# Kernel tuning notes

Measured on AMD Instinct MI355X. Metric: run time of the kernel, lower is better.

Reference implementation:

```python
"""One inference step (prompt group + sample group, same weights) of a hybrid decoder trunk.

Per layer (single mixer sub-layer, pre-norm, plain residual):
  xn = RMSNorm(x)
  [branch inputs | merge gates] = xn @ W_in              (one combined input projection)
  b0: gated DeltaNet (causal depthwise conv(4)+SiLU on q/k/v, L2-normed q/k, per-head
      decay g = -exp(A_log)*softplus(a+dt_bias), beta = sigmoid(b), delta rule computed in
      exact per-token-causal chunked (WY) form), gated RMSNorm * SiLU(z)
  b1: sliding-window (128) GQA, 16 q heads / 2 kv heads, learned per-head sinks in the
      softmax denominator, shared T5 relative-position bias (32 log buckets), * SiLU(gate)
  b2: cross-attention (4 heads) into 256 memory tokens, * SiLU(gate)
  h = x + ( sum_b sigmoid(G_b) * (o_b @ W_branch[b]) ) @ W_out
Final RMSNorm after the stack.

Inputs:
  x_prompt (BATCH, SEQ, D_MODEL), x_sample (DEC_BATCH, DEC_SEQ, D_MODEL)
  state_gdn (DEPTH, DEC_BATCH, GDN_H, GDN_DK, GDN_DV)
  state_gdn_conv (DEPTH, DEC_BATCH, CONV_W-1, GDN_CONV_CH)
  cache_swa_k, cache_swa_v (DEPTH, DEC_BATCH, min(WINDOW, PAST_LEN), SWA_KV, SWA_DH)
  cache_mem_k, cache_mem_v (DEPTH, DEC_BATCH, N_MEM, MEM_H, MEM_DH)
  mem_prompt (BATCH, N_MEM, D_MODEL), then the weights.
Returns the tuple:
  y_prompt (BATCH, SEQ, D_MODEL), y_sample (DEC_BATCH, DEC_SEQ, D_MODEL),
  gdn_state_p (DEPTH, BATCH, GDN_H, GDN_DK, GDN_DV),
  gdn_conv_p (DEPTH, BATCH, CONV_W-1, GDN_CONV_CH),
  swa_k_p, swa_v_p (DEPTH, BATCH, WINDOW, SWA_KV, SWA_DH),
  mem_k_p, mem_v_p (DEPTH, BATCH, N_MEM, MEM_H, MEM_DH),
  gdn_state_s (DEPTH, DEC_BATCH, GDN_H, GDN_DK, GDN_DV),
  gdn_conv_s (DEPTH, DEC_BATCH, CONV_W-1, GDN_CONV_CH),
  swa_k_s, swa_v_s (DEPTH, DEC_BATCH, min(WINDOW, PAST_LEN), SWA_KV, SWA_DH)
"""
import math, functools
import jax, jax.numpy as jnp
from jax import lax
import numpy as np

D_MODEL = 2048
BATCH = 2
SEQ = 8192
DEPTH = 1
DEC_BATCH = 128
DEC_SEQ = 4
PAST_LEN = 16384

N_BRANCH = 3
BR_W = 1024
GDN_H = 8
GDN_DK = 128
GDN_DV = 128
GDN_QK = GDN_H * GDN_DK
GDN_W = GDN_H * GDN_DV
GDN_CONV_CH = 2 * GDN_QK + GDN_W
CONV_W = 4
GDN_CHUNK = 64
SWA_H = 16
SWA_KV = 2
SWA_G = SWA_H // SWA_KV
SWA_DH = 64
SWA_QW = SWA_H * SWA_DH
SWA_KVW = SWA_KV * SWA_DH
WINDOW = 128
N_BUCKETS = 32
MAX_DISTANCE = 128
N_MEM = 256
MEM_H = 4
MEM_DH = 256
MEM_W = MEM_H * MEM_DH
NORM_EPS = 1e-6
IN_SIZES = (GDN_QK, GDN_QK, GDN_W, GDN_W, GDN_H, GDN_H,
            SWA_QW, SWA_KVW, SWA_KVW, SWA_QW,
            MEM_W, MEM_W,
            N_BRANCH * D_MODEL)
IN_COLS = sum(IN_SIZES)


def rmsnorm(x, w):
    xf = x.astype(jnp.float32)
    y = xf * lax.rsqrt(jnp.mean(xf * xf, axis=-1, keepdims=True) + NORM_EPS)
    return (y * w.astype(jnp.float32)).astype(x.dtype)


def l2norm(x):
    return x * lax.rsqrt(jnp.sum(x * x, axis=-1, keepdims=True) + NORM_EPS)


def t5_bucket(dist):
    n = jnp.maximum(dist, 0)
    max_exact = N_BUCKETS // 2
    nf = jnp.maximum(n, 1).astype(jnp.float32)
    large = max_exact + (jnp.log(nf / max_exact) / math.log(MAX_DISTANCE / max_exact)
                         * (N_BUCKETS - max_exact)).astype(jnp.int32)
    large = jnp.minimum(large, N_BUCKETS - 1)
    return jnp.where(n < max_exact, n, large)


def rel_bias_logits(dist, table):
    bias = table.astype(jnp.float32)[t5_bucket(dist)]
    return jnp.moveaxis(bias, -1, 0).reshape(SWA_KV, SWA_G, dist.shape[0], dist.shape[1])


def sink_softmax(logits, sink):
    m = jnp.maximum(jnp.max(logits, axis=-1, keepdims=True), sink)
    p = jnp.exp(logits - m)
    return p / (jnp.sum(p, axis=-1, keepdims=True) + jnp.exp(sink - m))


def causal_conv(x, prefix, w):
    L = x.shape[1]
    xp = jnp.concatenate([prefix.astype(x.dtype), x], axis=1)
    y = sum(xp[:, j:j + L] * w[j] for j in range(CONV_W))
    return y, xp[:, xp.shape[1] - (CONV_W - 1):]


def gated_delta_chunked(q, k, v, g, beta, s0):
    B, L, H, dk = q.shape
    dv = v.shape[-1]
    C = math.gcd(L, GDN_CHUNK)
    N = L // C

    def blocks(t):
        return jnp.moveaxis(t.reshape(B, N, C, H, -1), 3, 1)

    q, k, v = blocks(q), blocks(k), blocks(v)
    g = blocks(g[..., None])[..., 0]
    beta = blocks(beta[..., None])[..., 0]
    gc = jnp.cumsum(g, axis=-1)
    idx = jnp.arange(C)
    causal = idx[:, None] >= idx[None, :]
    decay = jnp.exp(jnp.where(causal, gc[..., :, None] - gc[..., None, :], -jnp.inf))
    k_beta = k * beta[..., None]
    a_strict = jnp.where(idx[:, None] > idx[None, :],
                         jnp.einsum('bhncd,bhnsd->bhncs', k_beta, k) * decay, 0.0)
    rhs = jnp.concatenate([v * beta[..., None], k_beta * jnp.exp(gc)[..., None]], axis=-1)
    sol = lax.linalg.triangular_solve(a_strict + jnp.eye(C, dtype=a_strict.dtype), rhs,
                                      left_side=True, lower=True, unit_diagonal=True)
    u, w = sol[..., :dv], sol[..., dv:]
    att = jnp.einsum('bhncd,bhnsd->bhncs', q, k) * decay
    q_dec = q * jnp.exp(gc)[..., None]
    k_tail = k * jnp.exp(gc[..., -1:] - gc)[..., None]
    g_tot = jnp.exp(gc[..., -1])

    def step(S, inp):
        qd, kt, uu, ww, aa, gt = inp
        v_new = uu - jnp.einsum('bhcd,bhde->bhce', ww, S)
        o = jnp.einsum('bhcd,bhde->bhce', qd, S) + jnp.einsum('bhcs,bhse->bhce', aa, v_new)
        S = S * gt[..., None, None] + jnp.einsum('bhcd,bhce->bhde', kt, v_new)
        return S, o

    xs = tuple(jnp.moveaxis(t, 2, 0) for t in (q_dec, k_tail, u, w, att, g_tot))
    s_fin, o = lax.scan(step, s0, xs)
    o = jnp.moveaxis(jnp.moveaxis(o, 0, 2), 1, 3).reshape(B, L, H, dv)
    return o, s_fin


def gdn_branch(gq, gk, gv, gz, gb, ga, conv_prefix, s0, conv_w, a_log, dt_bias, norm_w):
    B, L, _ = gq.shape
    qkv = jnp.concatenate([gq, gk, gv], axis=-1)
    conv, conv_new = causal_conv(qkv, conv_prefix, conv_w)
    conv = jax.nn.silu(conv.astype(jnp.float32))
    q = conv[..., :GDN_QK].reshape(B, L, GDN_H, GDN_DK)
    k = conv[..., GDN_QK:2 * GDN_QK].reshape(B, L, GDN_H, GDN_DK)
    v = conv[..., 2 * GDN_QK:].reshape(B, L, GDN_H, GDN_DV)
    q = l2norm(q) * (GDN_DK ** -0.5)
    k = l2norm(k)
    beta = jax.nn.sigmoid(gb.astype(jnp.float32))
    g = -jnp.exp(a_log.astype(jnp.float32)) * jax.nn.softplus(
        ga.astype(jnp.float32) + dt_bias.astype(jnp.float32))
    o, s_new = gated_delta_chunked(q, k, v, g, beta, s0.astype(jnp.float32))
    o = o * lax.rsqrt(jnp.mean(o * o, axis=-1, keepdims=True) + NORM_EPS) * norm_w.astype(jnp.float32)
    o = o * jax.nn.silu(gz.astype(jnp.float32).reshape(B, L, GDN_H, GDN_DV))
    return o.reshape(B, L, GDN_W).astype(gq.dtype), s_new.astype(s0.dtype), conv_new


def swa_prompt(q, k, v, sinks, table):
    B, L, _, _ = q.shape
    nb = L // WINDOW
    qb = q.reshape(B, nb, WINDOW, SWA_KV, SWA_G, SWA_DH)

    def with_prev(t):
        tb = t.reshape(B, nb, WINDOW, SWA_KV, SWA_DH)
        prev = jnp.pad(tb, ((0, 0), (1, 0), (0, 0), (0, 0), (0, 0)))[:, :-1]
        return jnp.concatenate([prev, tb], axis=2)

    kk, vv = with_prev(k), with_prev(v)
    qi = jnp.arange(WINDOW)[:, None] + WINDOW
    sj = jnp.arange(2 * WINDOW)[None, :]
    dist = qi - sj
    valid = (dist >= 0) & (dist < WINDOW)
    mask = valid[None] & ((jnp.arange(nb)[:, None, None] > 0) | (sj[None] >= WINDOW))
    logits = jnp.einsum('bnqkgd,bnskd->bnkgqs', qb, kk, preferred_element_type=jnp.float32)
    logits = logits * (SWA_DH ** -0.5) + rel_bias_logits(dist, table)
    logits = jnp.where(mask[None, :, None, None], logits, -jnp.inf)
    probs = sink_softmax(logits, sinks.astype(jnp.float32).reshape(SWA_KV, SWA_G, 1, 1))
    o = jnp.einsum('bnkgqs,bnskd->bnqkgd', probs.astype(v.dtype), vv)
    return o.reshape(B, L, SWA_QW), k[:, L - WINDOW:], v[:, L - WINDOW:]


def swa_sample(q, k, v, sinks, table, cache_k, cache_v):
    Bd, S, _, _ = q.shape
    Wb = cache_k.shape[1]
    kk = jnp.concatenate([cache_k.astype(k.dtype), k], axis=1)
    vv = jnp.concatenate([cache_v.astype(v.dtype), v], axis=1)
    dist = (Wb + jnp.arange(S))[:, None] - jnp.arange(Wb + S)[None, :]
    valid = (dist >= 0) & (dist < WINDOW)
    qg = q.reshape(Bd, S, SWA_KV, SWA_G, SWA_DH)
    logits = jnp.einsum('bqkgd,bskd->bkgqs', qg, kk, preferred_element_type=jnp.float32)
    logits = logits * (SWA_DH ** -0.5) + rel_bias_logits(dist, table)
    logits = jnp.where(valid, logits, -jnp.inf)
    probs = sink_softmax(logits, sinks.astype(jnp.float32).reshape(SWA_KV, SWA_G, 1, 1))
    o = jnp.einsum('bkgqs,bskd->bqkgd', probs.astype(v.dtype), vv)
    return o.reshape(Bd, S, SWA_QW), kk[:, S:], vv[:, S:]


def mem_kv(mem, norm_w, w_kv):
    B, M, _ = mem.shape
    kv = jnp.einsum('bmd,de->bme', rmsnorm(mem, norm_w), w_kv)
    return (kv[..., :MEM_W].reshape(B, M, MEM_H, MEM_DH),
            kv[..., MEM_W:].reshape(B, M, MEM_H, MEM_DH))


def mem_attend(q, mk, mv):
    B, L, _ = q.shape
    qh = q.reshape(B, L, MEM_H, MEM_DH)
    logits = jnp.einsum('blhd,bmhd->bhlm', qh, mk.astype(q.dtype),
                        preferred_element_type=jnp.float32) * (MEM_DH ** -0.5)
    probs = jax.nn.softmax(logits, axis=-1)
    o = jnp.einsum('bhlm,bmhd->blhd', probs.astype(q.dtype), mv.astype(q.dtype))
    return o.reshape(B, L, MEM_W)


def trunk_layer(x, conv_prefix, s0, swa_fn, mem_k, mem_v, norm_in, w_in, conv_w, a_log,
                dt_bias, gdn_norm, sinks, rel_table, w_branch, w_out):
    B, L, _ = x.shape
    xn = rmsnorm(x, norm_in)
    proj = jnp.einsum('bld,de->ble', xn, w_in)
    cuts = np.cumsum(IN_SIZES)[:-1].tolist()
    (gq, gk, gv, gz, gb, ga, sq, sk, sv, sz, mq, mz, mg) = jnp.split(proj, cuts, axis=-1)
    o_gdn, s_new, conv_new = gdn_branch(gq, gk, gv, gz, gb, ga, conv_prefix, s0,
                                        conv_w, a_log, dt_bias, gdn_norm)
    o_swa, k_win, v_win = swa_fn(sq.reshape(B, L, SWA_H, SWA_DH),
                                 sk.reshape(B, L, SWA_KV, SWA_DH),
                                 sv.reshape(B, L, SWA_KV, SWA_DH), sinks, rel_table)
    o_swa = o_swa * jax.nn.silu(sz)
    o_mem = mem_attend(mq, mem_k, mem_v) * jax.nn.silu(mz)
    gates = jax.nn.sigmoid(mg.astype(jnp.float32)).astype(x.dtype).reshape(B, L, N_BRANCH, D_MODEL)
    merged = sum(gates[:, :, n] * jnp.einsum('blc,cd->bld', o_n, w_branch[n])
                 for n, o_n in enumerate((o_gdn, o_swa, o_mem)))
    y = x + jnp.einsum('bld,de->ble', merged, w_out)
    return y, s_new, conv_new, k_win, v_win


def setup_inputs(seed: int = 0) -> dict:
    key = jax.random.key(seed)
    ks = jax.random.split(key, 24)
    f32 = jnp.float32

    def nrm(k, shape, scale):
        return jax.random.normal(k, shape, f32) * scale

    swa_buf = min(WINDOW, PAST_LEN)
    a_init = jax.random.uniform(ks[12], (DEPTH, GDN_H), f32, 1.0, 16.0)
    dt = jnp.exp(jax.random.uniform(ks[13], (DEPTH, GDN_H), f32, math.log(1e-3), math.log(1e-1)))
    return {
        'x_prompt': nrm(ks[0], (BATCH, SEQ, D_MODEL), 1.0),
        'x_sample': nrm(ks[1], (DEC_BATCH, DEC_SEQ, D_MODEL), 1.0),
        'state_gdn': nrm(ks[2], (DEPTH, DEC_BATCH, GDN_H, GDN_DK, GDN_DV), 0.3),
        'state_gdn_conv': nrm(ks[3], (DEPTH, DEC_BATCH, CONV_W - 1, GDN_CONV_CH), 1.0),
        'cache_swa_k': nrm(ks[4], (DEPTH, DEC_BATCH, swa_buf, SWA_KV, SWA_DH), 1.0),
        'cache_swa_v': nrm(ks[5], (DEPTH, DEC_BATCH, swa_buf, SWA_KV, SWA_DH), 1.0),
        'cache_mem_k': nrm(ks[6], (DEPTH, DEC_BATCH, N_MEM, MEM_H, MEM_DH), 1.0),
        'cache_mem_v': nrm(ks[7], (DEPTH, DEC_BATCH, N_MEM, MEM_H, MEM_DH), 1.0),
        'mem_prompt': nrm(ks[8], (BATCH, N_MEM, D_MODEL), 1.0),
        'norm_in': 1.0 + nrm(ks[9], (DEPTH, D_MODEL), 0.02),
        'w_in': nrm(ks[10], (DEPTH, D_MODEL, IN_COLS), D_MODEL ** -0.5),
        'gdn_conv_w': nrm(ks[11], (DEPTH, CONV_W, GDN_CONV_CH), CONV_W ** -0.5),
        'gdn_a_log': jnp.log(a_init),
        'gdn_dt_bias': dt + jnp.log(-jnp.expm1(-dt)),
        'gdn_norm': 1.0 + nrm(ks[14], (DEPTH, GDN_DV), 0.02),
        'swa_sinks': nrm(ks[15], (DEPTH, SWA_H), 0.5),
        'rel_bias': nrm(ks[16], (N_BUCKETS, SWA_H), 0.5),
        'norm_mem': 1.0 + nrm(ks[17], (DEPTH, D_MODEL), 0.02),
        'w_mem_kv': nrm(ks[18], (DEPTH, D_MODEL, 2 * MEM_W), D_MODEL ** -0.5),
        'w_branch': nrm(ks[19], (DEPTH, N_BRANCH, BR_W, D_MODEL), BR_W ** -0.5),
        'w_out': nrm(ks[20], (DEPTH, D_MODEL, D_MODEL), D_MODEL ** -0.5),
        'norm_f': 1.0 + nrm(ks[21], (D_MODEL,), 0.02),
    }


def reference(x_prompt, x_sample, state_gdn, state_gdn_conv, cache_swa_k, cache_swa_v,
              cache_mem_k, cache_mem_v, mem_prompt, norm_in, w_in, gdn_conv_w, gdn_a_log,
              gdn_dt_bias, gdn_norm, swa_sinks, rel_bias, norm_mem, w_mem_kv, w_branch,
              w_out, norm_f):
    hp, hs = x_prompt, x_sample
    B = x_prompt.shape[0]
    gdn_p, conv_p, swk_p, swv_p, mk_p, mv_p = [], [], [], [], [], []
    gdn_s, conv_s, swk_s, swv_s = [], [], [], []
    for l in range(DEPTH):
        weights = (norm_in[l], w_in[l], gdn_conv_w[l], gdn_a_log[l], gdn_dt_bias[l], gdn_norm[l],
                   swa_sinks[l], rel_bias, w_branch[l], w_out[l])
        mk, mv = mem_kv(mem_prompt, norm_mem[l], w_mem_kv[l])
        prefix0 = jnp.zeros((B, CONV_W - 1, GDN_CONV_CH), hp.dtype)
        s00 = jnp.zeros((B, GDN_H, GDN_DK, GDN_DV), hp.dtype)
        hp, s_new, c_new, k_new, v_new = trunk_layer(hp, prefix0, s00, swa_prompt, mk, mv, *weights)
        gdn_p.append(s_new); conv_p.append(c_new); swk_p.append(k_new); swv_p.append(v_new)
        mk_p.append(mk); mv_p.append(mv)
        swa_fn = functools.partial(swa_sample, cache_k=cache_swa_k[l], cache_v=cache_swa_v[l])
        hs, s_new, c_new, k_new, v_new = trunk_layer(hs, state_gdn_conv[l], state_gdn[l], swa_fn,
                                                     cache_mem_k[l], cache_mem_v[l], *weights)
        gdn_s.append(s_new); conv_s.append(c_new); swk_s.append(k_new); swv_s.append(v_new)
    y_prompt = rmsnorm(hp, norm_f)
    y_sample = rmsnorm(hs, norm_f)
    return (y_prompt, y_sample,
            jnp.stack(gdn_p), jnp.stack(conv_p), jnp.stack(swk_p), jnp.stack(swv_p),
            jnp.stack(mk_p), jnp.stack(mv_p),
            jnp.stack(gdn_s), jnp.stack(conv_s), jnp.stack(swk_s), jnp.stack(swv_s))
```

## Files before the change

### kernel.hip

```cpp
#include <hip/hip_runtime.h>
#include <hip/hip_cooperative_groups.h>
#include <cstdio>
#include <cstdint>
namespace cg = cooperative_groups;

#ifndef MK_N_LAUNCHES
#define MK_N_LAUNCHES 1
#endif

#define LAS __attribute__((address_space(3)))
typedef unsigned short bf16_t;
typedef short bf16x8 __attribute__((ext_vector_type(8)));
typedef float f32x4 __attribute__((ext_vector_type(4)));
typedef unsigned u32x4 __attribute__((ext_vector_type(4)));
typedef unsigned u32x2 __attribute__((ext_vector_type(2)));

constexpr int D = 2048, SEQ = 8192, MP = 2 * SEQ, MS = 512, M = MP + MS;
constexpr int IN_COLS = 14608;
constexpr int NIN = 58 * 256;
constexpr float EPS = 1e-6f;
__host__ __device__ __forceinline__ int win_src_col(int j) {
    if (j < 4096) return j;
    if (j < 5120) return 4112 + (j - 4096);
    if (j < 6144) return 5392 + (j - 5120);
    if (j < 7168) return 6416 + (j - 6144);
    if (j < 8192) return 7440 + (j - 7168);
    if (j < 14336) return 8464 + (j - 8192);
    if (j < 14592) return 5136 + (j - 14336);
    if (j < 14608) return 4096 + (j - 14592);
    return -1;
}
constexpr size_t O_YP = 0, O_YS = O_YP + (size_t)MP * D, O_GSP = O_YS + (size_t)MS * D, O_GCP = O_GSP + 2 * 8 * 128 * 128, O_SKP = O_GCP + 2 * 3 * 3072,
                 O_SVP = O_SKP + 2 * 128 * 128, O_MKP = O_SVP + 2 * 128 * 128, O_MVP = O_MKP + 512 * 1024, O_GSS = O_MVP + 512 * 1024,
                 O_GCS = O_GSS + (size_t)128 * 8 * 128 * 128, O_SKS = O_GCS + 128 * 3 * 3072, O_SVS = O_SKS + 128 * 128 * 128, O_END = O_SVS + 128 * 128 * 128;
static_assert(O_END == 58148864, "d_out map");
constexpr size_t al(size_t x) { return (x + 255) & ~(size_t)255; }
constexpr size_t WS_CTL = 0, WS_WB = 1u << 20, WS_WO = WS_WB + al((size_t)3 * 2048 * 1024 * 2), WS_WIN = WS_WO + al((size_t)2048 * 2048 * 2),
                 WS_WMKV = WS_WIN + al((size_t)NIN * 2048 * 2), WS_QKV = WS_WMKV + al((size_t)2048 * 2048 * 2), WS_GZ = WS_QKV + al((size_t)M * 3072 * 2),
                 WS_SQ = WS_GZ + al((size_t)M * 1024 * 2), WS_SZ = WS_SQ + al((size_t)M * 1024 * 2), WS_MQ = WS_SZ + al((size_t)M * 1024 * 2), WS_MZ = WS_MQ + al((size_t)M * 1024 * 2),
                 WS_SKV = WS_MZ + al((size_t)M * 1024 * 2), WS_GATES = WS_SKV + al((size_t)M * 256 * 2), WS_MEMN = WS_GATES + al((size_t)M * 6144 * 2),
                 WS_MEMKV = WS_MEMN + al((size_t)512 * 2048 * 2), WS_GAB = WS_MEMKV + al((size_t)512 * 2048 * 2), WS_ROWSS = WS_GAB + al((size_t)M * 16 * 4),
                 WS_G = WS_ROWSS + al((size_t)M * 4), WS_BETA = WS_G + al((size_t)M * 8 * 4), WS_BTAB = WS_BETA + al((size_t)M * 8 * 4), WS_END0 = WS_BTAB + al(16 * 128 * 4);
constexpr size_t WS_OG = WS_QKV, WS_OS = WS_OG + (size_t)M * 1024 * 2, WS_OM = WS_OS + (size_t)M * 1024 * 2, WS_MERGED = WS_SQ;
constexpr size_t WS_NEGW = WS_OG, WS_SN = WS_WIN, WS_OMS = WS_MEMN, WS_DELTA = WS_QKV;
constexpr size_t WS_UT = WS_END0, WS_ATT = WS_UT + al((size_t)2048 * 128 * 64 * 2), WS_GC = WS_ATT + al((size_t)2048 * 64 * 64 * 2), WS_DEC = WS_GC + al((size_t)MP * 8 * 4),
                 WS_GT = WS_DEC + al((size_t)2048 * 64 * 4), WS_MVT = WS_GT + al(2048 * 4), WS_VTS = WS_MVT + al((size_t)2 * 4 * 256 * 256 * 2), WS_SSQ = WS_VTS + al((size_t)2 * 2 * 64 * SEQ * 2 + 4096), WS_SSK = WS_SSQ + al((size_t)MP * 8 * 4), WS_END = WS_SSK + al((size_t)MP * 8 * 4);
constexpr size_t WS_PS = WS_UT, WS_YP = WS_UT + (size_t)3 * MS * 2048 * 2;
static_assert((size_t)3 * MS * 2048 * 2 + (size_t)4 * MS * 2048 * 4 <= (size_t)2048 * 128 * 64 * 2, "PS/YP fit in UT");
static_assert(WS_OM + (size_t)M * 1024 * 2 <= WS_GZ && WS_MERGED + (size_t)M * 2048 * 2 <= WS_MQ, "overlays");
static_assert((size_t)2048 * 64 * 128 * 2 <= (size_t)MP * 1024 * 2 && WS_SN + (size_t)2048 * 128 * 128 * 2 <= WS_QKV, "overlays 2");
static_assert(WS_END <= 670000000, "workspace budget");
constexpr size_t DO_XN = 0, DO_QN = 0, DO_KN = (size_t)M * 1024 * 2, DO_KT = 2 * (size_t)M * 1024 * 2, DO_VT = DO_KT + (size_t)2048 * 8192 * 2, DO_VNS = DO_VT + (size_t)2048 * 8192 * 2;
static_assert(DO_VNS + (size_t)512 * 1024 * 2 <= (size_t)M * D * 4, "y scratch");

constexpr int NWAVES = 8, NTHREADS = 512;
constexpr int LDS_CTL = 147456;
constexpr int LDS_BYTES = 147456 + 256;
constexpr int LDS_BT = 139264;

__device__ __forceinline__ float bf2f(unsigned v) { return __uint_as_float(v << 16); }
__device__ __forceinline__ unsigned f2bf(float f) { unsigned u = __float_as_uint(f); return (u + 0x7fffu + ((u >> 16) & 1u)) >> 16; }
__device__ __forceinline__ unsigned pk2(float lo, float hi) { return f2bf(lo) | (f2bf(hi) << 16); }
__device__ __forceinline__ float wave_sum(float v) {
#pragma unroll
    for (int o = 1; o < 64; o <<= 1) v += __shfl_xor(v, o);
    return v;
}
__device__ __forceinline__ float wave_max(float v) {
#pragma unroll
    for (int o = 1; o < 64; o <<= 1) v = fmaxf(v, __shfl_xor(v, o));
    return v;
}
__device__ __forceinline__ float sigmoidf_(float x) { return __builtin_amdgcn_rcpf(1.f + __expf(-x)); }
__device__ __forceinline__ float siluf_(float x) { return x * __builtin_amdgcn_rcpf(1.f + __expf(-x)); }
#define LDS_WAIT() asm volatile("s_waitcnt lgkmcnt(0)" ::: "memory")

namespace pg8 {
constexpr int BM = 256, BK = 64, HALF = 128, HTB = HALF * BK * 2, STAGE_BYTES = 8 * HTB, NXCD = 8, WGM = 8;
__host__ __device__ __forceinline__ int lds_byte(int r, int c) { const int st = (r >> 4) * 2 + (c >> 5), rr = r & 15, cc = c & 31, ob = rr * 64 + cc * 2; return st * 1024 + (ob ^ (((ob >> 9) & 1) << 5)); }
__host__ __device__ __forceinline__ void stage_rc(int b, int& R, int& C) { const int st = b / 1024, sb = b % 1024, swz = sb ^ (((sb >> 9) & 1) << 5); R = (st >> 1) * 16 + swz / 64; C = (st & 1) * 32 + (swz % 64) / 2; }
__host__ __device__ __forceinline__ int perm32(int rho) { const int n = rho >> 4, i = rho & 15; return 8 * (i >> 2) + 4 * n + (i & 3); }
struct Unit { int pm, pn, job; };
__device__ __forceinline__ void tile_of(int L, int nM, int nN, int& pm, int& pn) {
    const int nwg = nM * nN; int wgid = L;
    { const int q = nwg / NXCD, r = nwg % NXCD, xcd = wgid % NXCD, off = wgid / NXCD; wgid = (xcd < r ? xcd * (q + 1) : r * (q + 1) + (xcd - r) * q) + off; }
    const int nig = WGM * nN, gid = wgid / nig, fm = gid * WGM, gsz = (nM - fm) < WGM ? (nM - fm) : WGM;
    pm = fm + ((wgid % nig) % gsz); pn = (wgid % nig) / gsz;
}
__device__ __forceinline__ unsigned cvt_pk_bf16(float lo, float hi) { unsigned r; asm volatile("v_cvt_pk_bf16_f32 %0, %1, %2" : "=v"(r) : "v"(lo), "v"(hi)); return r; }

template <class Epi, class Sched, bool ALIGN_EPI = true>
__device__ __forceinline__ void gemm_phase(LAS unsigned char* lds, const int K, const Sched& S, const Epi& E) {
    const int tid = threadIdx.x, wid = __builtin_amdgcn_readfirstlane(tid >> 6), lane = tid & 63, wr = wid >> 2, wc = wid & 3, fr = lane & 15, fq = lane >> 4;
    unsigned voffA[2], voffB[2];
#pragma unroll
    for (int i = 0; i < 2; ++i) { int R, C; stage_rc(tid * 16 + i * 8192, R, C); const int Rb = ((R & ~31) + perm32(R & 31));
        voffA[i] = (unsigned)(R * K + C) * 2u; voffB[i] = (unsigned)(Rb * K + C) * 2u; }
    const size_t kstep = (size_t)(BK * 2);
    const size_t hstep = (size_t)HALF * K * 2;
    const unsigned ldsw = (unsigned)wid * 1024u;
    const int aoff = lds_byte(wr * 64 + fr, fq * 8), boff = lds_byte(wc * 32 + fr, fq * 8);
#define PG8_SA(b, h) (((b) * 2 + (h)) * HTB)
#define PG8_SB(b, h) ((4 + (b) * 2 + (h)) * HTB)
#define PG8_STAGE(bufoff, gbase, voff) do { _Pragma("unroll") for (int _i = 0; _i < 2; ++_i) \
        __builtin_amdgcn_global_load_lds((const unsigned*)((const char*)(gbase) + (voff)[_i]), (LAS unsigned*)(lds + (bufoff) + ldsw + _i * 8192), 16, 0, 0); } while (0)
#define PG8_LDA(dst, b, h) do { _Pragma("unroll") for (int m = 0; m < 4; ++m) _Pragma("unroll") for (int k = 0; k < 2; ++k) dst[m][k] = *(const LAS bf16x8*)(lds + PG8_SA(b, h) + aoff + m * 2048 + k * 1024); } while (0)
#define PG8_LDB(dst, b, h) do { _Pragma("unroll") for (int n = 0; n < 2; ++n) _Pragma("unroll") for (int k = 0; k < 2; ++k) dst[n][k] = *(const LAS bf16x8*)(lds + PG8_SB(b, h) + boff + n * 2048 + k * 1024); } while (0)
#define PG8_MMA(ai, bj, At, Bt) do { __builtin_amdgcn_s_setprio(1); _Pragma("unroll") for (int m = 0; m < 4; ++m) _Pragma("unroll") for (int n = 0; n < 2; ++n) _Pragma("unroll") for (int k = 0; k < 2; ++k) \
        acc[ai][bj][m][n] = __builtin_amdgcn_mfma_f32_16x16x32_bf16(Bt[n][k], At[m][k], acc[ai][bj][m][n], 0, 0, 0); __builtin_amdgcn_s_setprio(0); } while (0)
#define PG8_WAIT_V(n) asm volatile("s_waitcnt vmcnt(" #n ")" ::: "memory")
#define PG8_WAIT_L(n) asm volatile("s_waitcnt lgkmcnt(" #n ")" ::: "memory")
#define PG8_BAR __builtin_amdgcn_s_barrier()
#define PG8_SCHED __builtin_amdgcn_sched_barrier(0)
    Unit cur, nxt; int ui = 0;
    if (!S.next(0, cur)) return;
    f32x4 acc[2][2][4][2];
#pragma unroll
    for (int a = 0; a < 2; ++a)
#pragma unroll
        for (int b = 0; b < 2; ++b)
#pragma unroll
            for (int m = 0; m < 4; ++m)
#pragma unroll
                for (int n = 0; n < 2; ++n) acc[a][b][m][n] = (f32x4){0.f, 0.f, 0.f, 0.f};
    bf16x8 At[4][2], B0[2][2], B1[2][2];
    const char* cA; const char* cB; S.ptrs(cur, cA, cB);
    PG8_STAGE(PG8_SB(0, 0), cB, voffB); PG8_STAGE(PG8_SB(0, 1), cB + hstep, voffB); PG8_STAGE(PG8_SA(0, 0), cA, voffA); PG8_STAGE(PG8_SA(0, 1), cA + hstep, voffA);
    if (wr == 1) PG8_BAR;
    PG8_WAIT_V(2); PG8_BAR;
    PG8_STAGE(PG8_SB(1, 0), cB + kstep, voffB); PG8_STAGE(PG8_SA(1, 0), cA + kstep, voffA); PG8_STAGE(PG8_SB(1, 1), cB + hstep + kstep, voffB);
    PG8_WAIT_V(6); PG8_BAR;
    for (;;) {
        const bool has_next = S.next(ui + 1, nxt);
        const char* nA = cA; const char* nB = cB; if (has_next) S.ptrs(nxt, nA, nB);
        const int nt = S.ntiles(cur);
        for (int t = 0; t < nt; t += 2) {
            const bool last = (t == nt - 2);
            const char* a1 = cA + (size_t)(t + 1) * kstep;
            const char* a2 = last ? nA : cA + (size_t)(t + 2) * kstep; const char* b2 = last ? nB : cB + (size_t)(t + 2) * kstep;
            const char* a3 = a2 + kstep; const char* b3 = b2 + kstep;
            PG8_LDB(B0, 0, 0); PG8_LDB(B1, 0, 1); PG8_SCHED; PG8_LDA(At, 0, 0); PG8_STAGE(PG8_SA(1, 1), a1 + hstep, voffA);
            PG8_WAIT_V(8); PG8_WAIT_L(0); PG8_BAR; PG8_MMA(0, 0, At, B0); PG8_MMA(0, 1, At, B1); PG8_BAR; PG8_SCHED;
            PG8_LDA(At, 0, 1); PG8_STAGE(PG8_SB(0, 0), b2, voffB); PG8_STAGE(PG8_SB(0, 1), b2 + hstep, voffB); PG8_STAGE(PG8_SA(0, 0), a2, voffA);
            PG8_WAIT_V(8); PG8_WAIT_L(0); PG8_BAR; PG8_MMA(1, 0, At, B0); PG8_MMA(1, 1, At, B1); PG8_BAR; PG8_SCHED;
            PG8_LDB(B0, 1, 0); PG8_LDB(B1, 1, 1); PG8_SCHED; PG8_LDA(At, 1, 0); PG8_STAGE(PG8_SA(0, 1), a2 + hstep, voffA);
            PG8_WAIT_V(8); PG8_WAIT_L(0); PG8_BAR; PG8_MMA(0, 0, At, B0); PG8_MMA(0, 1, At, B1); PG8_BAR; PG8_SCHED;
            PG8_LDA(At, 1, 1); PG8_STAGE(PG8_SB(1, 0), b3, voffB); PG8_STAGE(PG8_SB(1, 1), b3 + hstep, voffB); PG8_STAGE(PG8_SA(1, 0), a3, voffA);
            PG8_WAIT_V(8); PG8_WAIT_L(0); PG8_BAR; PG8_MMA(1, 0, At, B0); PG8_MMA(1, 1, At, B1); PG8_BAR; PG8_SCHED;
        }
        if constexpr (ALIGN_EPI) { if (wr == 0) PG8_BAR; }
        E(acc, cur, wr, wc, fr, fq);
        if (!has_next) break;
#pragma unroll
        for (int a = 0; a < 2; ++a)
#pragma unroll
            for (int b = 0; b < 2; ++b)
#pragma unroll
                for (int m = 0; m < 4; ++m)
#pragma unroll
                    for (int n = 0; n < 2; ++n) acc[a][b][m][n] = (f32x4){0.f, 0.f, 0.f, 0.f};
        cur = nxt; cA = nA; cB = nB; ++ui;
        if constexpr (ALIGN_EPI) { if (wr == 1) PG8_BAR; }
    }
    PG8_WAIT_V(0);
    if constexpr (!ALIGN_EPI) { if (wr == 0) PG8_BAR; }
    PG8_BAR;
#undef PG8_SA
#undef PG8_SB
#undef PG8_STAGE
#undef PG8_LDA
#undef PG8_LDB
#undef PG8_MMA
#undef PG8_WAIT_V
#undef PG8_WAIT_L
#undef PG8_BAR
#undef PG8_SCHED
}
}

#define XB_TMO      128
#define XB_XCNT(j)  (256  + 64 * (j))
#define XB_XSUB(j)  (1280 + 64 * (j))
#define XB_XGEN(j)  (2304 + 64 * (j))
#define XB_TOP      3328
#define XB_TOPGEN   3392
#define XCD_BAR_WORDS 3456
#define XB_SPIN_CAP (1u << 20)
__device__ __forceinline__ unsigned xb_ld(unsigned* p)              { return __hip_atomic_load(p, __ATOMIC_RELAXED, __HIP_MEMORY_SCOPE_AGENT); }
__device__ __forceinline__ unsigned xb_add(unsigned* p, unsigned v) { return __hip_atomic_fetch_add(p, v, __ATOMIC_RELAXED, __HIP_MEMORY_SCOPE_AGENT); }
__device__ __forceinline__ unsigned xb_xcc_id() { return (unsigned)__builtin_amdgcn_s_getreg((3 << 11) | 20) & 0xFu; }
#define XB_SPIN(cond, bar) do { unsigned _sp = 0; while (cond) { __builtin_amdgcn_s_sleep(1); \
    if ((++_sp & 255u) == 0u) { if (xb_ld(&(bar)[XB_TMO])) break; if (_sp > XB_SPIN_CAP) { atomicAdd(&(bar)[XB_TMO], 1u); break; } } } } while (0)
struct XcdBarrier { unsigned* bar; unsigned x; volatile LAS unsigned* st; };
__device__ __forceinline__ XcdBarrier xcd_barrier_post(unsigned* bar, volatile LAS unsigned* st) {
    XcdBarrier b; b.bar = bar; b.x = xb_xcc_id(); b.st = st;
    if (threadIdx.x == 0) (void)xb_add(&bar[XB_XCNT(b.x)], 1u);
    return b;
}
__device__ __forceinline__ void xcd_barrier_complete(unsigned* bar, unsigned x, unsigned& nloc, unsigned& nx) {
    const unsigned G = gridDim.x * gridDim.y * gridDim.z;
    unsigned sum, cnt, mine, sp = 0u;
    for (;;) {
        sum = 0u; cnt = 0u; mine = 0u;
#pragma unroll
        for (unsigned j = 0; j < 16; ++j) { const unsigned c = xb_ld(&bar[XB_XCNT(j)]); sum += c; cnt += (c > 0u) ? 1u : 0u; mine = (j == x) ? c : mine; }
        if (sum == G) break;
        __builtin_amdgcn_s_sleep(1);
        if ((++sp & 255u) == 0u) { if (xb_ld(&bar[XB_TMO])) break; if (sp > XB_SPIN_CAP) { atomicAdd(&bar[XB_TMO], 1u); break; } }
    }
    nloc = mine > 0u ? mine : 1u; nx = cnt > 0u ? cnt : 1u;
}
__device__ __forceinline__ void xcd_barrier(const XcdBarrier& b) {
    asm volatile("s_waitcnt vmcnt(0)" ::: "memory");
    __syncthreads();
    if (threadIdx.x == 0) {
        unsigned* bar = b.bar;
        __builtin_amdgcn_s_waitcnt(0);
        unsigned nloc = b.st[0], nx = b.st[1];
        if (nloc == 0u) { xcd_barrier_complete(bar, b.x, nloc, nx); b.st[0] = nloc; b.st[1] = nx; }
        const unsigned old = xb_add(&bar[XB_XSUB(b.x)], 1u);
        const unsigned gen = old / nloc;
        if (old + 1u == (gen + 1u) * nloc) {
            __builtin_amdgcn_fence(__ATOMIC_RELEASE, "agent");
            asm volatile("s_waitcnt vmcnt(0)" ::: "memory");
            const unsigned og = xb_add(&bar[XB_TOP], 1u);
            const unsigned tg = og / nx;
            if (og + 1u == (tg + 1u) * nx) xb_add(&bar[XB_TOPGEN], 1u);
            else XB_SPIN(xb_ld(&bar[XB_TOPGEN]) == tg, bar);
            __builtin_amdgcn_fence(__ATOMIC_ACQUIRE, "agent");
            xb_add(&bar[XB_XGEN(b.x)], 1u);
            asm volatile("s_waitcnt vmcnt(0)" ::: "memory");
        } else {
            XB_SPIN(xb_ld(&bar[XB_XGEN(b.x)]) == gen, bar);
            __builtin_amdgcn_fence(__ATOMIC_ACQUIRE, "agent");
            asm volatile("s_waitcnt vmcnt(0)" ::: "memory");
        }
    }
    __syncthreads();
}

struct Args { const float* in[22]; float* out; unsigned char* ws; int ph_lo, ph_hi; };
enum { I_XP = 0, I_XS, I_SGDN, I_SCONV, I_CSK, I_CSV, I_CMK, I_CMV, I_MEMP, I_NORM_IN, I_WIN, I_CONVW, I_ALOG, I_DTB, I_GNORM, I_SINKS, I_RELB, I_NORM_MEM, I_WMKV, I_WBR, I_WOUT, I_NORMF };

struct Frame {
    LAS unsigned char* lds;
    int tid, lane, wave, G, bid;
    const float* const* in; float* out; unsigned char* ws;
};

template <bool WINMAP>
__device__ __forceinline__ void p0_transpose_item(const float* W, int K, int Nsrc, bf16_t* WT, LAS bf16_t* scr, int kb, int nb, int lane) {
    constexpr int TP = 130;
    const int k0 = 64 * kb, n0 = 128 * nb;
    const int dj = n0 + 4 * (lane & 31);
    const int sc = WINMAP ? win_src_col(dj) : dj;
    f32x4 v[32];
#pragma unroll
    for (int i = 0; i < 32; ++i) { const int kk = 2 * i + (lane >> 5); v[i] = sc >= 0 ? *(const f32x4*)(W + (size_t)(k0 + kk) * Nsrc + sc) : (f32x4){0.f, 0.f, 0.f, 0.f}; }
#pragma unroll
    for (int i = 0; i < 32; ++i) { const int kk = 2 * i + (lane >> 5); LAS unsigned* d = (LAS unsigned*)(scr + kk * TP + 4 * (lane & 31)); d[0] = pk2(v[i].x, v[i].y); d[1] = pk2(v[i].z, v[i].w); }
    LDS_WAIT(); asm volatile("" ::: "memory");
#pragma unroll 4
    for (int u = 0; u < 16; ++u) { const int e = lane + 64 * u, ch = e & 7, n = e >> 3; const LAS bf16_t* s = scr + (8 * ch) * TP + n;
        u32x4 o; o.x = (unsigned)s[0] | ((unsigned)s[TP] << 16); o.y = (unsigned)s[2 * TP] | ((unsigned)s[3 * TP] << 16);
        o.z = (unsigned)s[4 * TP] | ((unsigned)s[5 * TP] << 16); o.w = (unsigned)s[6 * TP] | ((unsigned)s[7 * TP] << 16);
        *(u32x4*)(WT + (size_t)(n0 + n) * K + k0 + 8 * ch) = o; }
    LDS_WAIT(); asm volatile("" ::: "memory");
}
__device__ __forceinline__ void rms_row_to_bf16(const float* xrow, const float* w, bf16_t* orow, int lane) {
    const f32x4* xr = (const f32x4*)xrow + lane; const f32x4* wr = (const f32x4*)w + lane;
    f32x4 v[8]; float s = 0.f;
#pragma unroll
    for (int j = 0; j < 8; ++j) { v[j] = xr[64 * j]; s += (v[j].x * v[j].x + v[j].y * v[j].y) + (v[j].z * v[j].z + v[j].w * v[j].w); }
    const float r = rsqrtf(wave_sum(s) * (1.f / D) + EPS);
    unsigned long long* o8 = (unsigned long long*)orow + lane;
#pragma unroll
    for (int j = 0; j < 8; ++j) { const f32x4 ww = wr[64 * j];
        o8[64 * j] = (unsigned long long)pk2(v[j].x * r * ww.x, v[j].y * r * ww.y) | ((unsigned long long)pk2(v[j].z * r * ww.z, v[j].w * r * ww.w) << 32); }
}
__device__ __forceinline__ int t5_bucket(int n) {
    if (n < 16) return n;
    int large = 16 + (int)(logf((float)n / 16.f) / 2.0794415416798357f * 16.f);
    return large < 31 ? large : 31;
}
__device__ __forceinline__ void p0_prologue(Frame& F) {
    LAS bf16_t* scr = (LAS bf16_t*)(F.lds + F.wave * 16896);
    const int gw = F.bid * NWAVES + F.wave, NGW = F.G * NWAVES;
    constexpr int I_IN = 32 * (NIN / 128), I_MKV = 32 * 16, I_BR = 16 * 16, I_OUT = 32 * 16;
    constexpr int NITEMS = I_IN + I_MKV + 3 * I_BR + I_OUT;
    bf16_t* WINT = (bf16_t*)(F.ws + WS_WIN); bf16_t* WMKVT = (bf16_t*)(F.ws + WS_WMKV); bf16_t* WBT = (bf16_t*)(F.ws + WS_WB); bf16_t* WOT = (bf16_t*)(F.ws + WS_WO);
    for (int it = gw; it < NITEMS; it += NGW) {
        int r = it;
        if (r < I_IN) { p0_transpose_item<true>(F.in[I_WIN], D, IN_COLS, WINT, scr, r / (NIN / 128), r % (NIN / 128), F.lane); continue; } r -= I_IN;
        if (r < I_MKV) { p0_transpose_item<false>(F.in[I_WMKV], D, 2048, WMKVT, scr, r / 16, r % 16, F.lane); continue; } r -= I_MKV;
        if (r < 3 * I_BR) { const int b = r / I_BR, q = r % I_BR; p0_transpose_item<false>(F.in[I_WBR] + (size_t)b * 1024 * 2048, 1024, 2048, WBT + (size_t)b * 2048 * 1024, scr, q / 16, q % 16, F.lane); continue; } r -= 3 * I_BR;
        p0_transpose_item<false>(F.in[I_WOUT], D, 2048, WOT, scr, r / 16, r % 16, F.lane);
    }
    bf16_t* XN = (bf16_t*)((unsigned char*)F.out + DO_XN); bf16_t* MEMN = (bf16_t*)(F.ws + WS_MEMN);
    for (int m = gw; m < M + 512; m += NGW) {
        if (m < MP) rms_row_to_bf16(F.in[I_XP] + (size_t)m * D, F.in[I_NORM_IN], XN + (size_t)m * D, F.lane);
        else if (m < M) rms_row_to_bf16(F.in[I_XS] + (size_t)(m - MP) * D, F.in[I_NORM_IN], XN + (size_t)m * D, F.lane);
        else rms_row_to_bf16(F.in[I_MEMP] + (size_t)(m - M) * D, F.in[I_NORM_MEM], MEMN + (size_t)(m - M) * D, F.lane);
    }
    float* BT = (float*)(F.ws + WS_BTAB);
    for (int i = F.bid * NTHREADS + F.tid; i < 16 * 128; i += F.G * NTHREADS) { const int h = i >> 7, dist = i & 127; BT[i] = F.in[I_RELB][t5_bucket(dist) * 16 + h]; }
}

struct SchedP1 {
    int G, c; const unsigned char* ws; const unsigned char* xn;
    __device__ __forceinline__ int ntiles(const pg8::Unit&) const { return D / 64; }
    static constexpr int NM = M / 256, NN = NIN / 256, NU0 = NM * NN, NU = NU0 + 16;
    __device__ __forceinline__ bool next(int i, pg8::Unit& u) const {
        const long L = (long)i * G + c; if (L >= NU) return false;
        if (L < NU0) { pg8::tile_of((int)L, NM, NN, u.pm, u.pn); u.job = 0; } else { const int q = (int)L - NU0; u.pm = q >> 3; u.pn = q & 7; u.job = 1; }
        return true;
    }
    __device__ __forceinline__ void ptrs(const pg8::Unit& u, const char*& A, const char*& B) const {
        const size_t tstep = (size_t)256 * D * 2;
        if (u.job == 0) { A = (const char*)xn + (size_t)u.pm * tstep; B = (const char*)ws + WS_WIN + (size_t)u.pn * tstep; }
        else { A = (const char*)ws + WS_MEMN + (size_t)u.pm * tstep; B = (const char*)ws + WS_WMKV + (size_t)u.pn * tstep; }
    }
};
struct EpiP1 {
    unsigned char* ws; float* out;
    __device__ __forceinline__ void operator()(const f32x4 (&acc)[2][2][4][2], const pg8::Unit& u, int wr, int wc, int fr, int fq) const {
        const int row0 = u.pm * 256 + wr * 64 + fr;
        const int cin = wc * 32 + 8 * fq;
        if (u.job == 1) {
            bf16_t* MK = (bf16_t*)(ws + WS_MEMKV);
#pragma unroll
            for (int ai = 0; ai < 2; ++ai)
#pragma unroll
                for (int m = 0; m < 4; ++m) { const int r = row0 + ai * 128 + m * 16;
#pragma unroll
                    for (int bj = 0; bj < 2; ++bj) { const int c = u.pn * 256 + bj * 128 + cin; const f32x4 v0 = acc[ai][bj][m][0], v1 = acc[ai][bj][m][1];
                        float* o = out + (c < 1024 ? O_MKP + (size_t)r * 1024 + c : O_MVP + (size_t)r * 1024 + (c - 1024));
                        *(f32x4*)o = v0; *(f32x4*)(o + 4) = v1;
                        u32x4 w; w.x = pg8::cvt_pk_bf16(v0[0], v0[1]); w.y = pg8::cvt_pk_bf16(v0[2], v0[3]); w.z = pg8::cvt_pk_bf16(v1[0], v1[1]); w.w = pg8::cvt_pk_bf16(v1[2], v1[3]);
                        *(u32x4*)(MK + (size_t)r * 2048 + c) = w;
                        if (c >= 1024) { bf16_t* MVT = (bf16_t*)(ws + WS_MVT) + ((size_t)((r >> 8) * 4 + ((c - 1024) >> 8)) * 256 + ((c - 1024) & 255)) * 256 + (r & 255);
                            MVT[0] = (bf16_t)(w.x & 0xffffu); MVT[256] = (bf16_t)(w.x >> 16); MVT[512] = (bf16_t)(w.y & 0xffffu); MVT[768] = (bf16_t)(w.y >> 16);
                            MVT[1024] = (bf16_t)(w.z & 0xffffu); MVT[1280] = (bf16_t)(w.z >> 16); MVT[1536] = (bf16_t)(w.w & 0xffffu); MVT[1792] = (bf16_t)(w.w >> 16); } } }
            return;
        }
        const int pn = u.pn;
        if (pn == 57) {
            if (wc == 0 && fq < 2) { float* GAB = (float*)(ws + WS_GAB);
#pragma unroll
                for (int ai = 0; ai < 2; ++ai)
#pragma unroll
                    for (int m = 0; m < 4; ++m) { const int r = row0 + ai * 128 + m * 16; float* o = GAB + (size_t)r * 16 + 8 * fq; *(f32x4*)o = acc[ai][0][m][0]; *(f32x4*)(o + 4) = acc[ai][0][m][1]; } }
            return;
        }
        bf16_t* base; int ld, ct, act = 0;
        if (pn < 12) { base = (bf16_t*)(ws + WS_QKV); ld = 3072; ct = pn; }
        else if (pn < 16) { base = (bf16_t*)(ws + WS_GZ); ld = 1024; ct = pn - 12; act = 1; }
        else if (pn < 20) { base = (bf16_t*)(ws + WS_SQ); ld = 1024; ct = pn - 16; }
        else if (pn < 24) { base = (bf16_t*)(ws + WS_SZ); ld = 1024; ct = pn - 20; act = 1; }
        else if (pn < 28) { base = (bf16_t*)(ws + WS_MQ); ld = 1024; ct = pn - 24; }
        else if (pn < 32) { base = (bf16_t*)(ws + WS_MZ); ld = 1024; ct = pn - 28; act = 1; }
        else if (pn < 56) { base = (bf16_t*)(ws + WS_GATES); ld = 6144; ct = pn - 32; act = 2; }
        else { base = (bf16_t*)(ws + WS_SKV); ld = 256; ct = 0; }
#pragma unroll
        for (int ai = 0; ai < 2; ++ai)
#pragma unroll
            for (int m = 0; m < 4; ++m) { bf16_t* rowp = base + (size_t)(row0 + ai * 128 + m * 16) * ld + ct * 256 + cin;
#pragma unroll
                for (int bj = 0; bj < 2; ++bj) { f32x4 v0 = acc[ai][bj][m][0], v1 = acc[ai][bj][m][1];
                    if (act == 1) {
#pragma unroll
                        for (int j = 0; j < 4; ++j) { v0[j] = siluf_(v0[j]); v1[j] = siluf_(v1[j]); } }
                    else if (act == 2) {
#pragma unroll
                        for (int j = 0; j < 4; ++j) { v0[j] = sigmoidf_(v0[j]); v1[j] = sigmoidf_(v1[j]); } }
                    u32x4 w; w.x = pg8::cvt_pk_bf16(v0[0], v0[1]); w.y = pg8::cvt_pk_bf16(v0[2], v0[3]); w.z = pg8::cvt_pk_bf16(v1[0], v1[1]); w.w = pg8::cvt_pk_bf16(v1[2], v1[3]);
                    *(u32x4*)(rowp + bj * 128) = w;
                    if (pn == 56 && bj == 1) { const int r = row0 + ai * 128 + m * 16;
                        if (r < MP) { bf16_t* vt = (bf16_t*)(ws + WS_VTS) + ((size_t)((r >> 13) * 2 + (cin >> 6)) * 64 + (cin & 63)) * SEQ + (r & (SEQ - 1));
                            vt[0] = (bf16_t)(w.x & 0xffffu); vt[SEQ] = (bf16_t)(w.x >> 16); vt[2 * SEQ] = (bf16_t)(w.y & 0xffffu); vt[3 * SEQ] = (bf16_t)(w.y >> 16);
                            vt[4 * SEQ] = (bf16_t)(w.z & 0xffffu); vt[5 * SEQ] = (bf16_t)(w.z >> 16); vt[6 * SEQ] = (bf16_t)(w.w & 0xffffu); vt[7 * SEQ] = (bf16_t)(w.w >> 16); } } } }
    }
};

__device__ __forceinline__ void gdn_gate_scalars(Frame& F, int r, int h) {
    const float* GAB = (const float*)(F.ws + WS_GAB); float* Gp = (float*)(F.ws + WS_G); float* Bp = (float*)(F.ws + WS_BETA);
    const float gb = GAB[(size_t)r * 16 + h], ga = GAB[(size_t)r * 16 + 8 + h];
    Bp[(size_t)r * 8 + h] = sigmoidf_(gb);
    const float xx = ga + F.in[I_DTB][h]; const float sp = xx > 20.f ? xx : log1pf(expf(xx));
    Gp[(size_t)r * 8 + h] = -expf(F.in[I_ALOG][h]) * sp;
}
__device__ __forceinline__ void conv_prompt_item(Frame& F, int item) {
    const int b = item >> 7, n = item & 127, row0 = b * SEQ + 64 * n, tid = F.tid;
    const bf16_t* QKV = (const bf16_t*)(F.ws + WS_QKV);
    bf16_t* QN = (bf16_t*)((unsigned char*)F.out + DO_QN); bf16_t* KN = (bf16_t*)((unsigned char*)F.out + DO_KN);
    bf16_t* KT = (bf16_t*)((unsigned char*)F.out + DO_KT); bf16_t* VT = (bf16_t*)((unsigned char*)F.out + DO_VT);
    const float* cw = F.in[I_CONVW];
    constexpr int SP = 136;
    LAS bf16_t* slab = (LAS bf16_t*)F.lds;
    { const int tok = tid >> 3, h = tid & 7; gdn_gate_scalars(F, row0 + tok, h); }
    const int t0 = tid >> 4, cg = (tid & 15) * 8;
    LAS float* cwl = (LAS float*)(F.lds + 32768);
    for (int i = tid; i < 4 * 3072 / 4; i += NTHREADS) ((LAS f32x4*)cwl)[i] = ((const f32x4*)cw)[i];
    __syncthreads();
    struct Slab { u32x4 x[2][4]; };
#define CONV_LOAD(S_, sl_) do { const int ch_ = ((sl_) >> 3) * 1024 + ((sl_) & 7) * 128 + cg; \
        _Pragma("unroll") for (int p = 0; p < 2; ++p) _Pragma("unroll") for (int j = 0; j < 4; ++j) { const int tk = t0 + 32 * p - 3 + j; \
            S_.x[p][j] = (64 * n + tk >= 0) ? *(const u32x4*)(QKV + (size_t)(row0 + tk) * 3072 + ch_) : (u32x4){0u, 0u, 0u, 0u}; } \
        } while (0)
#define CONV_SLAB(S_, sl_) do { const int part = (sl_) >> 3, h = (sl_) & 7; f32x4 wq[4][2]; \
        _Pragma("unroll") for (int j = 0; j < 4; ++j) { wq[j][0] = *(const LAS f32x4*)(cwl + j * 3072 + part * 1024 + h * 128 + cg); wq[j][1] = *(const LAS f32x4*)(cwl + j * 3072 + part * 1024 + h * 128 + cg + 4); } \
        _Pragma("unroll") for (int p = 0; p < 2; ++p) { \
            const int tok = t0 + 32 * p, r = row0 + tok; \
            float a[8]; \
            _Pragma("unroll") for (int e = 0; e < 8; ++e) a[e] = 0.f; \
            _Pragma("unroll") for (int j = 0; j < 4; ++j) { const u32x4 v = S_.x[p][j]; \
                a[0] += bf2f(v.x & 0xffffu) * wq[j][0][0]; a[1] += bf2f(v.x >> 16) * wq[j][0][1]; a[2] += bf2f(v.y & 0xffffu) * wq[j][0][2]; a[3] += bf2f(v.y >> 16) * wq[j][0][3]; \
                a[4] += bf2f(v.z & 0xffffu) * wq[j][1][0]; a[5] += bf2f(v.z >> 16) * wq[j][1][1]; a[6] += bf2f(v.w & 0xffffu) * wq[j][1][2]; a[7] += bf2f(v.w >> 16) * wq[j][1][3]; } \
            _Pragma("unroll") for (int e = 0; e < 8; ++e) a[e] = siluf_(a[e]); \
            if (part < 2) { float ss = ((a[0] * a[0] + a[1] * a[1]) + (a[2] * a[2] + a[3] * a[3])) + ((a[4] * a[4] + a[5] * a[5]) + (a[6] * a[6] + a[7] * a[7])); \
                ss += __shfl_xor(ss, 1); ss += __shfl_xor(ss, 2); ss += __shfl_xor(ss, 4); ss += __shfl_xor(ss, 8); \
                if (cg == 0) ((float*)(F.ws + (part == 0 ? WS_SSQ : WS_SSK)))[(size_t)(row0 + t0 + 32 * p) * 8 + h] = ss; } \
            u32x4 o4; o4.x = pk2(a[0], a[1]); o4.y = pk2(a[2], a[3]); o4.z = pk2(a[4], a[5]); o4.w = pk2(a[6], a[7]); \
            const size_t o = (size_t)r * 1024 + h * 128 + cg; \
            if (part == 0) *(u32x4*)(QN + o) = o4; \
            else { if (part == 1) *(u32x4*)(KN + o) = o4; *(LAS u32x4*)(slab + tok * SP + cg) = o4; } \
            if (n == 127 && tok >= 61) { const u32x4 raw = S_.x[p][3]; float* cdst = F.out + O_GCP + ((size_t)b * 3 + (tok - 61)) * 3072 + part * 1024 + h * 128 + cg; \
                *(f32x4*)cdst = (f32x4){bf2f(raw.x & 0xffffu), bf2f(raw.x >> 16), bf2f(raw.y & 0xffffu), bf2f(raw.y >> 16)}; \
                *(f32x4*)(cdst + 4) = (f32x4){bf2f(raw.z & 0xffffu), bf2f(raw.z >> 16), bf2f(raw.w & 0xffffu), bf2f(raw.w >> 16)}; } \
        } \
        if (part > 0) { \
            __syncthreads(); \
            bf16_t* dst = (part == 1 ? KT : VT) + (size_t)((b * 8 + h) * 128 + n) * 8192; \
            _Pragma("unroll") for (int u = 0; u < 2; ++u) { const int e = tid + 512 * u, chn = 16 * (e >> 7) + (e & 15), tg = 4 * ((e >> 6) & 1) + ((e >> 4) & 3); const LAS bf16_t* s = slab + (8 * tg) * SP + chn; \
                u32x4 o4; o4.x = (unsigned)s[0] | ((unsigned)s[SP] << 16); o4.y = (unsigned)s[2 * SP] | ((unsigned)s[3 * SP] << 16); \
                o4.z = (unsigned)s[4 * SP] | ((unsigned)s[5 * SP] << 16); o4.w = (unsigned)s[6 * SP] | ((unsigned)s[7 * SP] << 16); \
                *(u32x4*)(dst + e * 8) = o4; } \
            __syncthreads(); \
        } } while (0)
    Slab s0, s1, s2;
    CONV_LOAD(s0, 0); CONV_LOAD(s1, 1);
#pragma unroll 1
    for (int sl = 0; sl < 24; sl += 3) {
        CONV_LOAD(s2, sl + 2); CONV_SLAB(s0, sl);
        if (sl + 3 < 24) CONV_LOAD(s0, sl + 3); CONV_SLAB(s1, sl + 1);
        if (sl + 4 < 24) CONV_LOAD(s1, sl + 4); CONV_SLAB(s2, sl + 2);
    }
#undef CONV_LOAD
#undef CONV_SLAB
}
__device__ __forceinline__ void conv_sample_items(Frame& F) {
    const int gw = F.bid * NWAVES + F.wave, NGW = F.G * NWAVES, lane = F.lane;
    const bf16_t* QKV = (const bf16_t*)(F.ws + WS_QKV);
    bf16_t* QN = (bf16_t*)((unsigned char*)F.out + DO_QN); bf16_t* KN = (bf16_t*)((unsigned char*)F.out + DO_KN); bf16_t* VNS = (bf16_t*)((unsigned char*)F.out + DO_VNS);
    const float* cw = F.in[I_CONVW];
    for (int it = gw; it < 128 * 8; it += NGW) {
        const int bd = it >> 3, h = it & 7;
        float xr[3][7][2], wv[3][4][2];
#pragma unroll
        for (int part = 0; part < 3; ++part) { const int ch = part * 1024 + h * 128 + 2 * lane;
#pragma unroll
            for (int i = 0; i < 3; ++i) { const float2 p2 = *(const float2*)(F.in[I_SCONV] + ((size_t)bd * 3 + i) * 3072 + ch); xr[part][i][0] = p2.x; xr[part][i][1] = p2.y; }
#pragma unroll
            for (int i = 0; i < 4; ++i) { const unsigned v = *(const unsigned*)(QKV + (size_t)(MP + bd * 4 + i) * 3072 + ch); xr[part][3 + i][0] = bf2f(v & 0xffffu); xr[part][3 + i][1] = bf2f(v >> 16); }
#pragma unroll
            for (int j = 0; j < 4; ++j) { const float2 w2 = *(const float2*)(cw + j * 3072 + ch); wv[part][j][0] = w2.x; wv[part][j][1] = w2.y; } }
#pragma unroll
        for (int s = 0; s < 4; ++s) {
            const int r = MP + bd * 4 + s;
            float y[3][2];
#pragma unroll
            for (int part = 0; part < 3; ++part) { float a0 = 0.f, a1 = 0.f;
#pragma unroll
                for (int j = 0; j < 4; ++j) { a0 += xr[part][s + j][0] * wv[part][j][0]; a1 += xr[part][s + j][1] * wv[part][j][1]; }
                y[part][0] = siluf_(a0); y[part][1] = siluf_(a1); }
            const float sq = wave_sum(y[0][0] * y[0][0] + y[0][1] * y[0][1]), sk = wave_sum(y[1][0] * y[1][0] + y[1][1] * y[1][1]);
            const float rq = rsqrtf(sq + EPS) * 0.08838834764831845f, rk = rsqrtf(sk + EPS);
            const size_t o = (size_t)r * 1024 + h * 128 + 2 * lane;
            *(unsigned*)(QN + o) = pk2(y[0][0] * rq, y[0][1] * rq);
            *(unsigned*)(KN + o) = pk2(y[1][0] * rk, y[1][1] * rk);
            *(unsigned*)(VNS + (size_t)(r - MP) * 1024 + h * 128 + 2 * lane) = pk2(y[2][0], y[2][1]);
            if (lane == 0) gdn_gate_scalars(F, r, h);
            if (s >= 1) { float* cdst = F.out + O_GCS + ((size_t)bd * 3 + (s - 1)) * 3072;
#pragma unroll
                for (int part = 0; part < 3; ++part) { const int ch = part * 1024 + h * 128 + 2 * lane; *(float2*)(cdst + ch) = make_float2(xr[part][3 + s][0], xr[part][3 + s][1]); } }
        }
    }
}
__device__ __forceinline__ void p2_conv(Frame& F) {
    for (int it = F.bid; it < 256; it += F.G) conv_prompt_item(F, it);
    conv_sample_items(F);
}

__device__ __forceinline__ f32x4 mfma16(bf16x8 a, bf16x8 b, f32x4 c) { return __builtin_amdgcn_mfma_f32_16x16x32_bf16(a, b, c, 0, 0, 0); }
__device__ __forceinline__ u32x2 pack4(f32x4 v) { u32x2 r; r.x = pk2(v[0], v[1]); r.y = pk2(v[2], v[3]); return r; }
__device__ __forceinline__ void prep_item(Frame& F, int item) {
    const int b = item >> 7, n = item & 127, row0 = b * SEQ + 64 * n, lane = F.lane, h = F.wave, c = lane & 15, q = lane >> 4;
    const int ci = (b * 8 + h) * 128 + n;
    const bf16_t* QN = (const bf16_t*)((const unsigned char*)F.out + DO_QN); const bf16_t* KN = (const bf16_t*)((const unsigned char*)F.out + DO_KN);
    const bf16_t* KT = (const bf16_t*)((const unsigned char*)F.out + DO_KT) + (size_t)ci * 8192; const bf16_t* VT = (const bf16_t*)((const unsigned char*)F.out + DO_VT) + (size_t)ci * 8192;
    bf16_t* NEGW = (bf16_t*)(F.ws + WS_NEGW) + (size_t)ci * 8192; bf16_t* UT = (bf16_t*)(F.ws + WS_UT) + (size_t)ci * 8192; bf16_t* ATT = (bf16_t*)(F.ws + WS_ATT) + (size_t)ci * 4096;
    const float* Gp = (const float*)(F.ws + WS_G); const float* Bp = (const float*)(F.ws + WS_BETA);
    float* GC = (float*)(F.ws + WS_GC); float* DEC = (float*)(F.ws + WS_DEC); float* GT = (float*)(F.ws + WS_GT);
    LAS float* Als = (LAS float*)(F.lds + h * 18432);
    LAS float* gcs = Als + 4096; LAS float* bes = gcs + 64;
    float gc = Gp[(size_t)(row0 + lane) * 8 + h];
#pragma unroll
    for (int o = 1; o < 64; o <<= 1) { const float x = __shfl_up(gc, o); if (lane >= o) gc += x; }
    const float beta = Bp[(size_t)(row0 + lane) * 8 + h];
    const float gl = __shfl(gc, 63);
    const float sk = ((const float*)(F.ws + WS_SSK))[(size_t)(row0 + lane) * 8 + h], sq = ((const float*)(F.ws + WS_SSQ))[(size_t)(row0 + lane) * 8 + h];
    const float rk = rsqrtf(sk + EPS), rq = rsqrtf(sq + EPS) * 0.08838834764831845f;
    LAS float* rks = bes + 64; LAS float* rqs = rks + 64;
    gcs[lane] = gc; bes[lane] = beta; rks[lane] = rk; rqs[lane] = rq;
    GC[(size_t)(row0 + lane) * 8 + h] = __expf(gc) * rq; DEC[(size_t)ci * 64 + lane] = __expf(gl - gc) * rk; if (lane == 0) GT[ci] = __expf(gl);
    LDS_WAIT(); asm volatile("" ::: "memory");
    bf16x8 kf[4][4];
#pragma unroll
    for (int mt = 0; mt < 4; ++mt)
#pragma unroll
        for (int s = 0; s < 4; ++s) { const size_t o = (size_t)(row0 + 16 * mt + c) * 1024 + h * 128 + 32 * s + 8 * q; kf[mt][s] = *(const bf16x8*)(KN + o); }
#pragma unroll
    for (int mi = 0; mi < 4; ++mi) {
        const int ii = 16 * mi + c; const float gci = gcs[ii], bi = bes[ii] * rks[ii], rqi = rqs[ii];
        const bf16_t* qrow_p = QN + (size_t)(row0 + ii) * 1024 + h * 128 + 8 * q;
#pragma unroll
        for (int nj = 0; nj < 4; ++nj) {
            u32x2 av; av.x = 0u; av.y = 0u;
            if (nj <= mi) {
                f32x4 dk = {0.f, 0.f, 0.f, 0.f}, dq = {0.f, 0.f, 0.f, 0.f};
#pragma unroll
                for (int s = 0; s < 4; ++s) { dk = mfma16(kf[nj][s], kf[mi][s], dk); dq = mfma16(kf[nj][s], *(const bf16x8*)(qrow_p + 32 * s), dq); }
                const f32x4 gj = *(const LAS f32x4*)(gcs + 16 * nj + 4 * q), rkj = *(const LAS f32x4*)(rks + 16 * nj + 4 * q);
                f32x4 a, at;
#pragma unroll
                for (int r = 0; r < 4; ++r) { const int jj = 16 * nj + 4 * q + r; const float e = __expf(gci - gj[r]);
                    a[r] = (ii > jj) ? bi * rkj[r] * dk[r] * e : 0.f; at[r] = (ii >= jj) ? rqi * rkj[r] * dq[r] * e : 0.f; }
                *(LAS f32x4*)(Als + ii * 64 + 16 * nj + 4 * q) = a;
                av = pack4(at);
            }
            *(u32x2*)(ATT + ((mi * 2 + (nj >> 1)) * 64 + (2 * (nj & 1) + (q >> 1)) * 16 + c) * 8 + 4 * (q & 1)) = av;
        }
    }
    LDS_WAIT();
    float t[64];
#pragma unroll
    for (int i = 0; i < 64; ++i) {
        float acc = (lane == i) ? 1.f : 0.f;
#pragma unroll
        for (int m4 = 0; m4 < i; m4 += 4) { const f32x4 a = *(const LAS f32x4*)(Als + i * 64 + m4);
            acc -= a[0] * t[m4]; if (m4 + 1 < i) acc -= a[1] * t[m4 + 1]; if (m4 + 2 < i) acc -= a[2] * t[m4 + 2]; if (m4 + 3 < i) acc -= a[3] * t[m4 + 3]; }
        t[i] = acc;
    }
    LAS bf16_t* T1 = (LAS bf16_t*)Als; LAS bf16_t* T2 = T1 + 64 * 72;
    const float s1 = beta, s2 = -beta * __expf(gc) * rk;
    LDS_WAIT();
#pragma unroll
    for (int i = 0; i < 64; ++i) { T1[i * 72 + lane] = (bf16_t)f2bf(t[i] * s1); T2[i * 72 + lane] = (bf16_t)f2bf(t[i] * s2); }
    LDS_WAIT();
    bf16x8 t1f[4][2], t2f[4][2];
#pragma unroll
    for (int it = 0; it < 4; ++it)
#pragma unroll
        for (int s = 0; s < 2; ++s) { t1f[it][s] = *(const LAS bf16x8*)(T1 + (16 * it + c) * 72 + 32 * s + 8 * q); t2f[it][s] = *(const LAS bf16x8*)(T2 + (16 * it + c) * 72 + 32 * s + 8 * q); }
#pragma unroll 2
    for (int dt = 0; dt < 8; ++dt) {
        bf16x8 vb[2], ka[2];
#pragma unroll
        for (int s = 0; s < 2; ++s) { vb[s] = *(const bf16x8*)(VT + ((dt * 2 + s) * 64 + lane) * 8); ka[s] = *(const bf16x8*)(KT + ((dt * 2 + s) * 64 + lane) * 8); }
#pragma unroll
        for (int it = 0; it < 4; ++it) {
            f32x4 du = {0.f, 0.f, 0.f, 0.f}, dw = {0.f, 0.f, 0.f, 0.f};
            du = mfma16(t1f[it][0], vb[0], du); dw = mfma16(ka[0], t2f[it][0], dw);
            if (it >= 2) { du = mfma16(t1f[it][1], vb[1], du); dw = mfma16(ka[1], t2f[it][1], dw); }
            *(u32x2*)(UT + ((dt * 2 + (it >> 1)) * 64 + (2 * (it & 1) + (q >> 1)) * 16 + c) * 8 + 4 * (q & 1)) = pack4(du);
            *(u32x2*)(NEGW + ((it * 4 + (dt >> 1)) * 64 + (2 * (dt & 1) + (q >> 1)) * 16 + c) * 8 + 4 * (q & 1)) = pack4(dw);
        }
    }
    LDS_WAIT();
}
__device__ __forceinline__ void p2_prep(Frame& F) { for (int it = F.bid; it < 256; it += F.G) { prep_item(F, it); __syncthreads(); } }

__device__ __forceinline__ void scan_item(Frame& F, int bh, int sl) {
    const int lane = F.lane, w = F.wave, c = lane & 15, q = lane >> 4, dvs = 16 * sl;
    const bf16_t* KT = (const bf16_t*)((const unsigned char*)F.out + DO_KT); const bf16_t* NEGW = (const bf16_t*)(F.ws + WS_NEGW);
    bf16_t* UT = (bf16_t*)(F.ws + WS_UT); bf16_t* SN = (bf16_t*)(F.ws + WS_SN);
    const float* DEC = (const float*)(F.ws + WS_DEC); const float* GT = (const float*)(F.ws + WS_GT);
    LAS bf16_t* SS = (LAS bf16_t*)F.lds;
    LAS bf16_t* VS = SS + 16 * 136;
    LAS bf16_t* VU = VS + 16 * 72;
    f32x4 Sacc = {0.f, 0.f, 0.f, 0.f};
    for (int e = F.tid; e < 16 * 136 / 2; e += NTHREADS) ((LAS unsigned*)SS)[e] = 0u;
    struct Ops { bf16x8 wf[4], kf[2]; u32x2 u2; f32x4 dec4; float gt; };
#define SCAN_LOAD(o, n_) do { const size_t ci__ = (size_t)bh * 128 + ((n_) < 128 ? (n_) : 127); \
        _Pragma("unroll") for (int s = 0; s < 2; ++s) o.kf[s] = *(const bf16x8*)(KT + ci__ * 8192 + ((w * 2 + s) * 64 + lane) * 8); \
        o.gt = GT[ci__]; \
        if (w < 4) { _Pragma("unroll") for (int s = 0; s < 4; ++s) o.wf[s] = *(const bf16x8*)(NEGW + ci__ * 8192 + ((w * 4 + s) * 64 + lane) * 8); \
            o.u2 = *(const u32x2*)(UT + ci__ * 8192 + ((sl * 2 + (w >> 1)) * 64 + (2 * (w & 1) + (q >> 1)) * 16 + c) * 8 + 4 * (q & 1)); o.dec4 = *(const f32x4*)(DEC + ci__ * 64 + 16 * w + 4 * q); } } while (0)
#define SCAN_STEP(o, n_) do { const size_t ci = (size_t)bh * 128 + (n_); \
        if (w < 4) { \
            f32x4 v = {bf2f(o.u2.x & 0xffffu), bf2f(o.u2.x >> 16), bf2f(o.u2.y & 0xffffu), bf2f(o.u2.y >> 16)}; \
            _Pragma("unroll") for (int s = 0; s < 4; ++s) { const bf16x8 sf = *(const LAS bf16x8*)(SS + c * 136 + 32 * s + 8 * q); v = mfma16(o.wf[s], sf, v); } \
            *(LAS u32x2*)(VU + c * 72 + 16 * w + 4 * q) = pack4(v); \
            const f32x4 vd = v * o.dec4; \
            *(LAS u32x2*)(VS + c * 72 + 16 * w + 4 * q) = pack4(vd); \
        } else if (w == 4) {   \
            _Pragma("unroll") for (int u = 0; u < 4; ++u) {   \
                *(u32x4*)(SN + ci * 16384 + ((sl * 4 + u) * 64 + lane) * 8) = *(const LAS u32x4*)(SS + c * 136 + 32 * u + 8 * q); } \
        } \
        asm volatile("s_waitcnt lgkmcnt(0)" ::: "memory"); __builtin_amdgcn_s_barrier(); asm volatile("" ::: "memory"); \
        Sacc = Sacc * o.gt; \
        _Pragma("unroll") for (int s = 0; s < 2; ++s) { const bf16x8 vf = *(const LAS bf16x8*)(VS + c * 72 + 32 * s + 8 * q); Sacc = mfma16(o.kf[s], vf, Sacc); } \
        if (w == 5) {   \
            _Pragma("unroll") for (int u = 0; u < 2; ++u) { \
                *(u32x4*)(UT + ci * 8192 + ((sl * 2 + u) * 64 + lane) * 8) = *(const LAS u32x4*)(VU + c * 72 + 32 * u + 8 * q); } } \
        { const u32x2 sp = pack4(Sacc); *(LAS u32x2*)(SS + c * 136 + 16 * w + 4 * q) = sp; } \
        asm volatile("s_waitcnt lgkmcnt(0)" ::: "memory"); __builtin_amdgcn_s_barrier(); asm volatile("" ::: "memory"); } while (0)
    Ops o0, o1, o2, o3;
    SCAN_LOAD(o0, 0); SCAN_LOAD(o1, 1); SCAN_LOAD(o2, 2);
    asm volatile("s_waitcnt lgkmcnt(0)" ::: "memory"); __builtin_amdgcn_s_barrier(); asm volatile("" ::: "memory");
#pragma unroll 1
    for (int n0 = 0; n0 < 128; n0 += 4) {
        SCAN_LOAD(o3, n0 + 3); SCAN_STEP(o0, n0);
        SCAN_LOAD(o0, n0 + 4); SCAN_STEP(o1, n0 + 1);
        SCAN_LOAD(o1, n0 + 5); SCAN_STEP(o2, n0 + 2);
        SCAN_LOAD(o2, n0 + 6); SCAN_STEP(o3, n0 + 3);
    }
#undef SCAN_LOAD
#undef SCAN_STEP
    float* so = F.out + O_GSP + (size_t)bh * 16384;
#pragma unroll
    for (int r = 0; r < 4; ++r) so[(size_t)(16 * w + 4 * q + r) * 128 + dvs + c] = Sacc[r];
}

__device__ __forceinline__ void gdn_out_item(Frame& F, int item) {
    const int b = item >> 7, n = item & 127, row0 = b * SEQ + 64 * n, lane = F.lane, h = F.wave, c = lane & 15, q = lane >> 4;
    const size_t ci = (size_t)(b * 8 + h) * 128 + n;
    const bf16_t* QN = (const bf16_t*)((const unsigned char*)F.out + DO_QN);
    const bf16_t* SN = (const bf16_t*)(F.ws + WS_SN) + ci * 16384; const bf16_t* VNT = (const bf16_t*)(F.ws + WS_UT) + ci * 8192; const bf16_t* ATT = (const bf16_t*)(F.ws + WS_ATT) + ci * 4096;
    const float* GC = (const float*)(F.ws + WS_GC); const bf16_t* GZ = (const bf16_t*)(F.ws + WS_GZ); bf16_t* OG = (bf16_t*)(F.ws + WS_OG); const float* gn = F.in[I_GNORM];
    LAS bf16_t* ol = (LAS bf16_t*)(F.lds + h * 18432);
    bf16x8 qf[4][4], af[4][2]; float egc[4], ss[4];
#pragma unroll
    for (int it = 0; it < 4; ++it) { const int i = 16 * it + c; const size_t r = (size_t)row0 + i;
#pragma unroll
        for (int s = 0; s < 4; ++s) qf[it][s] = *(const bf16x8*)(QN + r * 1024 + h * 128 + 32 * s + 8 * q);
#pragma unroll
        for (int s = 0; s < 2; ++s) af[it][s] = *(const bf16x8*)(ATT + ((it * 2 + s) * 64 + lane) * 8);
        egc[it] = GC[r * 8 + h]; ss[it] = 0.f; }
#pragma unroll 1
    for (int dt = 0; dt < 8; ++dt) {
        bf16x8 sf[4], vf[2];
#pragma unroll
        for (int s = 0; s < 4; ++s) sf[s] = *(const bf16x8*)(SN + ((dt * 4 + s) * 64 + lane) * 8);
#pragma unroll
        for (int s = 0; s < 2; ++s) vf[s] = *(const bf16x8*)(VNT + ((dt * 2 + s) * 64 + lane) * 8);
#pragma unroll
        for (int it = 0; it < 4; ++it) {
            f32x4 a = {0.f, 0.f, 0.f, 0.f};
#pragma unroll
            for (int s = 0; s < 4; ++s) a = mfma16(sf[s], qf[it][s], a);
            a = a * egc[it];
#pragma unroll
            for (int s = 0; s < 2; ++s) a = mfma16(vf[s], af[it][s], a);
            ss[it] += (a[0] * a[0] + a[1] * a[1]) + (a[2] * a[2] + a[3] * a[3]);
            *(LAS u32x2*)(ol + (16 * it + c) * 136 + 16 * dt + 4 * q) = pack4(a);
        }
    }
    float rs[4];
#pragma unroll
    for (int it = 0; it < 4; ++it) { float s = ss[it]; s += __shfl_xor(s, 16); s += __shfl_xor(s, 32); rs[it] = rsqrtf(s * (1.f / 128.f) + EPS); }
    LDS_WAIT();
#pragma unroll
    for (int it = 0; it < 4; ++it)
#pragma unroll
        for (int dt = 0; dt < 8; ++dt) { const size_t o = ((size_t)row0 + 16 * it + c) * 1024 + h * 128 + 16 * dt + 4 * q; const u32x2 z = *(const u32x2*)(GZ + o); const f32x4 g4 = *(const f32x4*)(gn + 16 * dt + 4 * q);
            const u32x2 pv = *(const LAS u32x2*)(ol + (16 * it + c) * 136 + 16 * dt + 4 * q); f32x4 v;
            v[0] = bf2f(pv.x & 0xffffu) * rs[it] * g4[0] * bf2f(z.x & 0xffffu); v[1] = bf2f(pv.x >> 16) * rs[it] * g4[1] * bf2f(z.x >> 16);
            v[2] = bf2f(pv.y & 0xffffu) * rs[it] * g4[2] * bf2f(z.y & 0xffffu); v[3] = bf2f(pv.y >> 16) * rs[it] * g4[3] * bf2f(z.y >> 16);
            *(u32x2*)(OG + o) = pack4(v); }
    LDS_WAIT();
}

__device__ __forceinline__ void gdn_seq_item(Frame& F, int row0, int L, int h, const float* S0, float* Sout, bf16_t* OG) {
    const bf16_t* QN = (const bf16_t*)((unsigned char*)F.out + DO_QN); const bf16_t* KN = (const bf16_t*)((unsigned char*)F.out + DO_KN); const bf16_t* VNS = (const bf16_t*)((unsigned char*)F.out + DO_VNS);
    const float* Gp = (const float*)(F.ws + WS_G); const float* Bp = (const float*)(F.ws + WS_BETA);
    const int tid = F.tid, dvc = tid & 127, dkq = tid >> 7;
    constexpr int TB = 32;
    LAS float* sq = (LAS float*)F.lds;
    LAS float* sk = sq + TB * 128;
    LAS float* sv = sk + TB * 128;
    LAS float* sg = sv + TB * 128;
    LAS float* red = sg + 2 * TB;
    LAS float* redqk = red + 2 * 2 * 4 * 128;
    float S[32];
#pragma unroll
    for (int i = 0; i < 32; ++i) S[i] = S0 ? S0[(size_t)(32 * dkq + i) * 128 + dvc] : 0.f;
    int buf = 0;
    for (int t0 = 0; t0 < L; t0 += TB) {
        const int nb = (L - t0) < TB ? (L - t0) : TB;
        __syncthreads();
        for (int e = tid; e < nb * 128; e += NTHREADS) { const int tt = e >> 7, c = e & 127; const size_t o = (size_t)(row0 + t0 + tt) * 1024 + h * 128 + c;
            sq[e] = bf2f(QN[o]); sk[e] = bf2f(KN[o]); sv[e] = bf2f(VNS[o - (size_t)MP * 1024]); }
        if (tid < nb) { sg[tid] = expf(Gp[(size_t)(row0 + t0 + tid) * 8 + h]); sg[TB + tid] = Bp[(size_t)(row0 + t0 + tid) * 8 + h]; }
        __syncthreads();
        for (int tt = 0; tt < nb; ++tt) {
            const LAS float* kq = sk + tt * 128 + 32 * dkq; const LAS float* qq = sq + tt * 128 + 32 * dkq;
            float pk = 0.f, pq = 0.f, pqk = 0.f;
#pragma unroll
            for (int i = 0; i < 32; ++i) { const float kk = kq[i], qv = qq[i]; pk += kk * S[i]; pq += qv * S[i]; pqk += qv * kk; }
            LAS float* rb = red + buf * 1024;
            rb[dkq * 128 + dvc] = pk; rb[512 + dkq * 128 + dvc] = pq; if (dvc == 0) redqk[buf * 4 + dkq] = pqk;
            __syncthreads();
            const float kS = (rb[dvc] + rb[128 + dvc]) + (rb[256 + dvc] + rb[384 + dvc]);
            const float qS = (rb[512 + dvc] + rb[640 + dvc]) + (rb[768 + dvc] + rb[896 + dvc]);
            const float qk = (redqk[buf * 4] + redqk[buf * 4 + 1]) + (redqk[buf * 4 + 2] + redqk[buf * 4 + 3]);
            const float e = sg[tt], beta = sg[TB + tt];
            const float vnew = beta * (sv[tt * 128 + dvc] - e * kS);
            const float o = e * qS + qk * vnew;
#pragma unroll
            for (int i = 0; i < 32; ++i) S[i] = e * S[i] + kq[i] * vnew;
            if (dkq == 0) OG[(size_t)(row0 + t0 + tt) * 1024 + h * 128 + dvc] = (bf16_t)f2bf(o);
            buf ^= 1;
        }
    }
#pragma unroll
    for (int i = 0; i < 32; ++i) Sout[(size_t)(32 * dkq + i) * 128 + dvc] = S[i];
    __syncthreads();
}
__device__ __forceinline__ void p2_gdn_sample(Frame& F, int wk, int nwk, int lo, int hi) {
    bf16_t* OG = (bf16_t*)(F.ws + WS_OG);
    for (int q = lo + wk; q < hi; q += nwk) { const int bd = q >> 3, h = q & 7; gdn_seq_item(F, MP + bd * 4, 4, h, F.in[I_SGDN] + (size_t)q * 16384, F.out + O_GSS + (size_t)q * 16384, OG); }
}
__device__ __forceinline__ void p2_gdn_norm_sample(Frame& F) {
    const int gw = F.bid * NWAVES + F.wave, NGW = F.G * NWAVES, lane = F.lane;
    bf16_t* OG = (bf16_t*)(F.ws + WS_OG); const bf16_t* GZ = (const bf16_t*)(F.ws + WS_GZ); const float* gn = F.in[I_GNORM];
    for (int it = gw; it < MS * 8; it += NGW) {
        const size_t o = (size_t)(MP + (it >> 3)) * 1024 + (it & 7) * 128 + 2 * lane;
        const unsigned v = *(const unsigned*)(OG + o), z = *(const unsigned*)(GZ + o);
        const float a = bf2f(v & 0xffffu), b = bf2f(v >> 16);
        const float r = rsqrtf(wave_sum(a * a + b * b) * (1.f / 128.f) + EPS);
        *(unsigned*)(OG + o) = pk2(a * r * gn[2 * lane] * bf2f(z & 0xffffu), b * r * gn[2 * lane + 1] * bf2f(z >> 16));
    }
}

__device__ __forceinline__ void swa_wave_item(Frame& F, bool sample, int bidx, int t, int kv) {
    const int lane = F.lane;
    LAS float* qs = (LAS float*)(F.lds + F.wave * 8192);
    LAS float* ps = qs + 512;
    const bf16_t* SQ = (const bf16_t*)(F.ws + WS_SQ); const bf16_t* SKV = (const bf16_t*)(F.ws + WS_SKV); const bf16_t* SZ = (const bf16_t*)(F.ws + WS_SZ);
    const float* BT = (const float*)(F.ws + WS_BTAB);
    const int row = sample ? MP + bidx * 4 + t : bidx * SEQ + t;
    const int qpos = sample ? 128 + t : t;
    for (int e = lane; e < 512; e += 64) qs[e] = bf2f(SQ[(size_t)row * 1024 + kv * 512 + e]);
    LDS_WAIT();
#pragma unroll 1
    for (int u = 0; u < 2; ++u) {
        const int j = lane + 64 * u; const int kp = qpos - j;
        float kr[64];
        const bool valid = kp >= 0;
        if (valid) {
            if (sample && kp < 128) { const float* p = F.in[I_CSK] + (((size_t)bidx * 128 + kp) * 2 + kv) * 64;
#pragma unroll
                for (int d = 0; d < 64; d += 4) { const f32x4 v = *(const f32x4*)(p + d); kr[d] = v.x; kr[d + 1] = v.y; kr[d + 2] = v.z; kr[d + 3] = v.w; } }
            else { const int krow = sample ? MP + bidx * 4 + (kp - 128) : bidx * SEQ + kp; const bf16_t* p = SKV + (size_t)krow * 256 + kv * 64;
#pragma unroll
                for (int d = 0; d < 64; d += 8) { const u32x4 v = *(const u32x4*)(p + d);
                    kr[d] = bf2f(v.x & 0xffffu); kr[d + 1] = bf2f(v.x >> 16); kr[d + 2] = bf2f(v.y & 0xffffu); kr[d + 3] = bf2f(v.y >> 16);
                    kr[d + 4] = bf2f(v.z & 0xffffu); kr[d + 5] = bf2f(v.z >> 16); kr[d + 6] = bf2f(v.w & 0xffffu); kr[d + 7] = bf2f(v.w >> 16); } }
        } else {
#pragma unroll
            for (int d = 0; d < 64; ++d) kr[d] = 0.f;
        }
#pragma unroll 1
        for (int g = 0; g < 8; ++g) { float a = 0.f;
#pragma unroll
            for (int d = 0; d < 64; d += 4) { const f32x4 qv = *(const LAS f32x4*)(qs + g * 64 + d); a += kr[d] * qv.x + kr[d + 1] * qv.y + kr[d + 2] * qv.z + kr[d + 3] * qv.w; }
            ps[g * 128 + j] = valid ? a * 0.125f + BT[(kv * 8 + g) * 128 + j] : -INFINITY; }
    }
    LDS_WAIT();
    float inv[8];
#pragma unroll
    for (int g = 0; g < 8; ++g) {
        const float sink = F.in[I_SINKS][kv * 8 + g];
        const float l0 = ps[g * 128 + lane], l1 = ps[g * 128 + 64 + lane];
        const float mx = fmaxf(wave_max(fmaxf(l0, l1)), sink);
        const float p0 = __expf(l0 - mx), p1 = __expf(l1 - mx);
        const float den = wave_sum(p0 + p1) + __expf(sink - mx);
        inv[g] = 1.f / den;
        ps[g * 128 + lane] = p0; ps[g * 128 + 64 + lane] = p1;
    }
    LDS_WAIT();
    float o[8];
#pragma unroll
    for (int g = 0; g < 8; ++g) o[g] = 0.f;
#pragma unroll 1
    for (int j0 = 0; j0 < 128; j0 += 8) {
        float vv[8];
#pragma unroll
        for (int u = 0; u < 8; ++u) { int kp = qpos - (j0 + u); kp = kp < 0 ? 0 : kp;
            if (sample && kp < 128) vv[u] = F.in[I_CSV][(((size_t)bidx * 128 + kp) * 2 + kv) * 64 + lane];
            else { const int krow = sample ? MP + bidx * 4 + (kp - 128) : bidx * SEQ + kp; vv[u] = bf2f(SKV[(size_t)krow * 256 + 128 + kv * 64 + lane]); } }
#pragma unroll
        for (int u = 0; u < 8; ++u)
#pragma unroll
            for (int g = 0; g < 8; ++g) o[g] += ps[g * 128 + j0 + u] * vv[u];
    }
    bf16_t* OS = (bf16_t*)(F.ws + WS_OS);
#pragma unroll
    for (int g = 0; g < 8; ++g) { const size_t oo = (size_t)row * 1024 + (kv * 8 + g) * 64 + lane; OS[oo] = (bf16_t)f2bf(o[g] * inv[g] * bf2f(SZ[oo])); }
    LDS_WAIT();
}
__device__ __forceinline__ bf16x8 cat8(u32x2 a, u32x2 b) { u32x4 t; t.x = a.x; t.y = a.y; t.z = b.x; t.w = b.y; return __builtin_bit_cast(bf16x8, t); }
__device__ __forceinline__ void mem_mfma_item(Frame& F, int b, int h, int qt) {
    const int lane = F.lane, c = lane & 15, q = lane >> 4;
    const bf16_t* Kp = (const bf16_t*)(F.ws + WS_MEMKV) + (size_t)(b * 256) * 2048 + h * 256;
    const bf16_t* VTp = (const bf16_t*)(F.ws + WS_MVT) + (size_t)((b * 4 + h) * 256) * 256;
    const bf16_t* MQ = (const bf16_t*)(F.ws + WS_MQ); const bf16_t* MZ = (const bf16_t*)(F.ws + WS_MZ); bf16_t* OM = (bf16_t*)(F.ws + WS_OM);
    const size_t qrow = (size_t)b * SEQ + 16 * qt + c;
    bf16x8 qf[8];
#pragma unroll
    for (int s = 0; s < 8; ++s) qf[s] = *(const bf16x8*)(MQ + qrow * 1024 + h * 256 + 32 * s + 8 * q);
    f32x4 sacc[16];
#pragma unroll
    for (int mt = 0; mt < 16; ++mt) { f32x4 a = {0.f, 0.f, 0.f, 0.f};
#pragma unroll
        for (int s = 0; s < 8; ++s) a = mfma16(*(const bf16x8*)(Kp + (size_t)(16 * mt + c) * 2048 + 32 * s + 8 * q), qf[s], a);
        sacc[mt] = a; }
    float mx = -INFINITY;
#pragma unroll
    for (int mt = 0; mt < 16; ++mt) mx = fmaxf(mx, fmaxf(fmaxf(sacc[mt][0], sacc[mt][1]), fmaxf(sacc[mt][2], sacc[mt][3])));
    mx = fmaxf(mx, __shfl_xor(mx, 16)); mx = fmaxf(mx, __shfl_xor(mx, 32));
    float sum = 0.f; const float sc = 0.0625f * 1.4426950408889634f;
#pragma unroll
    for (int mt = 0; mt < 16; ++mt)
#pragma unroll
        for (int r = 0; r < 4; ++r) { const float p = exp2f((sacc[mt][r] - mx) * sc); sacc[mt][r] = p; sum += p; }
    sum += __shfl_xor(sum, 16); sum += __shfl_xor(sum, 32);
    const float inv = 1.f / sum;
    bf16x8 pf[8];
#pragma unroll
    for (int ks = 0; ks < 8; ++ks) pf[ks] = cat8(pack4(sacc[2 * ks]), pack4(sacc[2 * ks + 1]));
#pragma unroll 4
    for (int dt = 0; dt < 16; ++dt) { f32x4 o = {0.f, 0.f, 0.f, 0.f};
#pragma unroll
        for (int ks = 0; ks < 8; ++ks) { const bf16_t* vp = VTp + (size_t)(16 * dt + c) * 256 + 32 * ks + 4 * q;
            o = mfma16(cat8(*(const u32x2*)vp, *(const u32x2*)(vp + 16)), pf[ks], o); }
        const size_t oo = qrow * 1024 + h * 256 + 16 * dt + 4 * q; const u32x2 z = *(const u32x2*)(MZ + oo);
        o[0] *= inv * bf2f(z.x & 0xffffu); o[1] *= inv * bf2f(z.x >> 16); o[2] *= inv * bf2f(z.y & 0xffffu); o[3] *= inv * bf2f(z.y >> 16);
        *(u32x2*)(OM + oo) = pack4(o); }
}
__device__ __forceinline__ void swa_mfma_item(Frame& F, int b, int h, int a) {
    const int lane = F.lane, c = lane & 15, q = lane >> 4, kv = h >> 3;
    const bf16_t* SQ = (const bf16_t*)(F.ws + WS_SQ); const bf16_t* SKV = (const bf16_t*)(F.ws + WS_SKV); const bf16_t* SZ = (const bf16_t*)(F.ws + WS_SZ); bf16_t* OS = (bf16_t*)(F.ws + WS_OS);
    const bf16_t* VTp = (const bf16_t*)(F.ws + WS_VTS) + (size_t)((b * 2 + kv) * 64) * SEQ;
    const LAS float* BTl = (const LAS float*)(F.lds + LDS_BT) + h * 128;
    const size_t qrow = (size_t)b * SEQ + 16 * a + c;
    bf16x8 qf[2];
#pragma unroll
    for (int s = 0; s < 2; ++s) qf[s] = *(const bf16x8*)(SQ + qrow * 1024 + h * 64 + 32 * s + 8 * q);
    f32x4 p[10];
    const float sink = F.in[I_SINKS][h];
    float mx = sink;
#pragma unroll
    for (int u = 0; u < 9; ++u) {
        const int kbase = 16 * (a - 8 + u);
        f32x4 d = {0.f, 0.f, 0.f, 0.f};
        if (kbase >= 0) {
#pragma unroll
            for (int s = 0; s < 2; ++s) d = mfma16(*(const bf16x8*)(SKV + ((size_t)b * SEQ + kbase + c) * 256 + kv * 64 + 32 * s + 8 * q), qf[s], d);
        }
#pragma unroll
        for (int r = 0; r < 4; ++r) { const int dist = (16 * a + c) - (kbase + 4 * q + r); const bool valid = kbase >= 0 && dist >= 0 && dist < 128;
            const float l = valid ? d[r] * 0.125f + BTl[dist & 127] : -INFINITY; d[r] = l; mx = fmaxf(mx, l); }
        p[u] = d;
    }
    mx = fmaxf(mx, __shfl_xor(mx, 16)); mx = fmaxf(mx, __shfl_xor(mx, 32));
    float sum = 0.f;
#pragma unroll
    for (int u = 0; u < 9; ++u)
#pragma unroll
        for (int r = 0; r < 4; ++r) { const float e = __expf(p[u][r] - mx); p[u][r] = e; sum += e; }
    p[9] = (f32x4){0.f, 0.f, 0.f, 0.f};
    sum += __shfl_xor(sum, 16); sum += __shfl_xor(sum, 32);
    const float inv = 1.f / (sum + __expf(sink - mx));
    bf16x8 pf[5];
#pragma unroll
    for (int ks = 0; ks < 5; ++ks) pf[ks] = cat8(pack4(p[2 * ks]), pack4(p[2 * ks + 1]));
#pragma unroll
    for (int dt = 0; dt < 4; ++dt) { f32x4 o = {0.f, 0.f, 0.f, 0.f};
#pragma unroll
        for (int ks = 0; ks < 5; ++ks) { int m0 = 16 * (a - 8 + 2 * ks) + 4 * q, m1 = m0 + 16;
            m0 = m0 < 0 ? 0 : m0; m1 = m1 < 0 ? 0 : (m1 > SEQ - 4 ? SEQ - 4 : m1);
            const bf16_t* vp = VTp + (size_t)(16 * dt + c) * SEQ;
            o = mfma16(cat8(*(const u32x2*)(vp + m0), *(const u32x2*)(vp + m1)), pf[ks], o); }
        const size_t oo = qrow * 1024 + h * 64 + 16 * dt + 4 * q; const u32x2 z = *(const u32x2*)(SZ + oo);
        o[0] *= inv * bf2f(z.x & 0xffffu); o[1] *= inv * bf2f(z.x >> 16); o[2] *= inv * bf2f(z.y & 0xffffu); o[3] *= inv * bf2f(z.y >> 16);
        *(u32x2*)(OS + oo) = pack4(o); }
}
__device__ __forceinline__ void swa_wg_item(Frame& F, int b, int kv, int qb) {
    int lane_ = F.lane, tid_ = F.tid; asm volatile("" : "+v"(lane_), "+v"(tid_));
    const int lane = lane_, c = lane & 15, q = lane >> 4, tid = tid_, h = kv * 8 + F.wave;
    const bf16_t* SQ = (const bf16_t*)(F.ws + WS_SQ); const bf16_t* SKV = (const bf16_t*)(F.ws + WS_SKV); const bf16_t* SZ = (const bf16_t*)(F.ws + WS_SZ); bf16_t* OS = (bf16_t*)(F.ws + WS_OS);
    const bf16_t* VTg = (const bf16_t*)(F.ws + WS_VTS) + (size_t)((b * 2 + kv) * 64) * SEQ;
    LAS unsigned char* Kl = F.lds; LAS unsigned char* Vl = F.lds + 32768;
    const LAS float* BTl = (const LAS float*)(F.lds + LDS_BT) + h * 128;
    const int kstart = 128 * (qb - 1);
    __syncthreads();
    {   u32x4 kr[4], vr[4];
#pragma unroll
        for (int u = 0; u < 4; ++u) { const int p = tid + 512 * u, key = p >> 3, ch = p & 7;
            kr[u] = (kstart + key >= 0) ? *(const u32x4*)(SKV + ((size_t)b * SEQ + kstart + key) * 256 + kv * 64 + ch * 8) : (u32x4){0u, 0u, 0u, 0u};
            const int d = p >> 5, c16 = p & 31;
            vr[u] = (kstart + c16 * 8 >= 0) ? *(const u32x4*)(VTg + (size_t)d * SEQ + kstart + c16 * 8) : (u32x4){0u, 0u, 0u, 0u}; }
#pragma unroll
        for (int u = 0; u < 4; ++u) { const int p = tid + 512 * u, key = p >> 3, ch = p & 7;
            *(LAS u32x4*)(Kl + key * 128 + ((ch ^ ((key >> 1) & 7)) << 4)) = kr[u];
            const int d = p >> 5, c16 = p & 31;
            *(LAS u32x4*)(Vl + d * 512 + (((2 * c16) ^ (2 * (d & 15))) << 3)) = vr[u]; } }
    __syncthreads();
    const float L2E = 1.4426950408889634f;
    const float sink = F.in[I_SINKS][h] * L2E;
    float bias[9][4];
#pragma unroll
    for (int u = 0; u < 9; ++u)
#pragma unroll
        for (int r = 0; r < 4; ++r) { const int dist = 128 - 16 * u + c - 4 * q - r; bias[u][r] = (dist >= 0 && dist < 128) ? BTl[dist & 127] * L2E : -INFINITY; }
    bf16x8 qfa[8][2];
#pragma unroll
    for (int ap = 0; ap < 8; ++ap)
#pragma unroll
        for (int s = 0; s < 2; ++s) qfa[ap][s] = *(const bf16x8*)(SQ + ((size_t)b * SEQ + 128 * qb + 16 * ap + c) * 1024 + h * 64 + 32 * s + 8 * q);
#pragma unroll
    for (int ap = 0; ap < 8; ++ap) {
        const size_t qrow = (size_t)b * SEQ + 128 * qb + 16 * ap + c;
        bf16x8 qf[2]; qf[0] = qfa[ap][0]; qf[1] = qfa[ap][1];
        LAS bf16_t* ow = (LAS bf16_t*)(F.lds + 65536 + F.wave * 2304);
        u32x4 zz[2];
#pragma unroll
        for (int u = 0; u < 2; ++u) { const int p = lane + 64 * u; zz[u] = *(const u32x4*)(SZ + ((size_t)b * SEQ + 128 * qb + 16 * ap + (p >> 3)) * 1024 + h * 64 + (p & 7) * 8); }
        f32x4 p[10]; float mx = sink;
#pragma unroll
        for (int u = 0; u < 9; ++u) {
            const int wt = ap + u, row = 16 * wt + c;
            f32x4 d = {0.f, 0.f, 0.f, 0.f};
#pragma unroll
            for (int s = 0; s < 2; ++s) d = mfma16(*(const LAS bf16x8*)(Kl + row * 128 + (((4 * s + q) ^ ((row >> 1) & 7)) << 4)), qf[s], d);
            const float tmask = ((qb > 0) || (wt >= 8)) ? 0.f : -INFINITY;
#pragma unroll
            for (int r = 0; r < 4; ++r) { const float l = d[r] * (0.125f * L2E) + (bias[u][r] + tmask); d[r] = l; mx = fmaxf(mx, l); }
            p[u] = d;
        }
        mx = fmaxf(mx, __shfl_xor(mx, 16)); mx = fmaxf(mx, __shfl_xor(mx, 32));
        float sum = 0.f;
#pragma unroll
        for (int u = 0; u < 9; ++u)
#pragma unroll
            for (int r = 0; r < 4; ++r) { const float e = exp2f(p[u][r] - mx); p[u][r] = e; sum += e; }
        p[9] = (f32x4){0.f, 0.f, 0.f, 0.f};
        sum += __shfl_xor(sum, 16); sum += __shfl_xor(sum, 32);
        const float inv = 1.f / (sum + exp2f(sink - mx));
        bf16x8 pf[5];
#pragma unroll
        for (int ks = 0; ks < 5; ++ks) pf[ks] = cat8(pack4(p[2 * ks]), pack4(p[2 * ks + 1]));
#pragma unroll
        for (int dt = 0; dt < 4; ++dt) { f32x4 o = {0.f, 0.f, 0.f, 0.f}; const int dd = 16 * dt + c; const LAS unsigned char* vrow = Vl + dd * 512; const int sw = 2 * (dd & 15);
#pragma unroll
            for (int ks = 0; ks < 5; ++ks) { const int wt0 = ap + 2 * ks; int wt1 = wt0 + 1; wt1 = wt1 > 15 ? 15 : wt1;
                const u32x2 v0 = *(const LAS u32x2*)(vrow + (((4 * wt0 + q) ^ sw) << 3)), v1 = *(const LAS u32x2*)(vrow + (((4 * wt1 + q) ^ sw) << 3));
                o = mfma16(cat8(v0, v1), pf[ks], o); }
            o = o * inv; *(LAS u32x2*)(ow + c * 72 + 16 * dt + 4 * q) = pack4(o); }
        LDS_WAIT();
#pragma unroll
        for (int u = 0; u < 2; ++u) { const int p = lane + 64 * u, rr = p >> 3, ch = p & 7; const u32x4 pv = *(const LAS u32x4*)(ow + rr * 72 + ch * 8), z = zz[u]; u32x4 w;
            w.x = pk2(bf2f(pv.x & 0xffffu) * bf2f(z.x & 0xffffu), bf2f(pv.x >> 16) * bf2f(z.x >> 16)); w.y = pk2(bf2f(pv.y & 0xffffu) * bf2f(z.y & 0xffffu), bf2f(pv.y >> 16) * bf2f(z.y >> 16));
            w.z = pk2(bf2f(pv.z & 0xffffu) * bf2f(z.z & 0xffffu), bf2f(pv.z >> 16) * bf2f(z.z >> 16)); w.w = pk2(bf2f(pv.w & 0xffffu) * bf2f(z.w & 0xffffu), bf2f(pv.w >> 16) * bf2f(z.w >> 16));
            *(u32x4*)(OS + ((size_t)b * SEQ + 128 * qb + 16 * ap + rr) * 1024 + h * 64 + ch * 8) = w; }
        LDS_WAIT(); asm volatile("" ::: "memory");
    }
}
__device__ __forceinline__ void mem_wg_item(Frame& F, int b, int h, int qblk) {
    int lane_ = F.lane, tid_ = F.tid; asm volatile("" : "+v"(lane_), "+v"(tid_));
    const int lane = lane_, c = lane & 15, q = lane >> 4, tid = tid_, w = F.wave;
    const bf16_t* Kg = (const bf16_t*)(F.ws + WS_MEMKV) + (size_t)(b * 256) * 2048 + h * 256;
    const bf16_t* VTg = (const bf16_t*)(F.ws + WS_MVT) + (size_t)((b * 4 + h) * 256) * 256;
    const bf16_t* MQ = (const bf16_t*)(F.ws + WS_MQ); const bf16_t* MZ = (const bf16_t*)(F.ws + WS_MZ); bf16_t* OM = (bf16_t*)(F.ws + WS_OM);
    LAS unsigned char* L = F.lds;
    __syncthreads();
#pragma unroll
    for (int hf = 0; hf < 2; ++hf) { u32x4 kr[8];
#pragma unroll
        for (int u = 0; u < 8; ++u) { const int p = tid + 512 * (u + 8 * hf), key = p >> 5, ch = p & 31; kr[u] = *(const u32x4*)(Kg + (size_t)key * 2048 + ch * 8); }
#pragma unroll
        for (int u = 0; u < 8; ++u) { const int p = tid + 512 * (u + 8 * hf), key = p >> 5, ch = p & 31; *(LAS u32x4*)(L + key * 512 + ((ch ^ (key & 15)) << 4)) = kr[u]; } }
    __syncthreads();
    size_t qrow[2];
#pragma unroll
    for (int t = 0; t < 2; ++t) qrow[t] = (size_t)b * SEQ + 256 * qblk + 32 * w + 16 * t + c;
    f32x4 sacc[2][16];
#pragma unroll
    for (int mt = 0; mt < 16; ++mt) { sacc[0][mt] = (f32x4){0.f, 0.f, 0.f, 0.f}; sacc[1][mt] = (f32x4){0.f, 0.f, 0.f, 0.f}; }
    bf16x8 qn0 = *(const bf16x8*)(MQ + qrow[0] * 1024 + h * 256 + 8 * q), qn1 = *(const bf16x8*)(MQ + qrow[1] * 1024 + h * 256 + 8 * q);
#pragma unroll 1
    for (int s = 0; s < 8; ++s) {
        const bf16x8 q0 = qn0, q1 = qn1; const int sn = s < 7 ? s + 1 : 7;
        qn0 = *(const bf16x8*)(MQ + qrow[0] * 1024 + h * 256 + 32 * sn + 8 * q); qn1 = *(const bf16x8*)(MQ + qrow[1] * 1024 + h * 256 + 32 * sn + 8 * q);
#pragma unroll
        for (int mt = 0; mt < 16; ++mt) { const int row = 16 * mt + c;
            const bf16x8 kf = *(const LAS bf16x8*)(L + row * 512 + (((4 * s + q) ^ (row & 15)) << 4));
            sacc[0][mt] = mfma16(kf, q0, sacc[0][mt]); sacc[1][mt] = mfma16(kf, q1, sacc[1][mt]); }
        asm volatile("" ::: "memory");
    }
    float inv[2]; bf16x8 pf[2][8];
    const float sc = 0.0625f * 1.4426950408889634f;
#pragma unroll
    for (int t = 0; t < 2; ++t) { float mx = -INFINITY;
#pragma unroll
        for (int mt = 0; mt < 16; ++mt) mx = fmaxf(mx, fmaxf(fmaxf(sacc[t][mt][0], sacc[t][mt][1]), fmaxf(sacc[t][mt][2], sacc[t][mt][3])));
        mx = fmaxf(mx, __shfl_xor(mx, 16)); mx = fmaxf(mx, __shfl_xor(mx, 32));
        float sum = 0.f;
#pragma unroll
        for (int mt = 0; mt < 16; ++mt)
#pragma unroll
            for (int r = 0; r < 4; ++r) { const float e = exp2f((sacc[t][mt][r] - mx) * sc); sacc[t][mt][r] = e; sum += e; }
        sum += __shfl_xor(sum, 16); sum += __shfl_xor(sum, 32); inv[t] = 1.f / sum;
#pragma unroll
        for (int ks = 0; ks < 8; ++ks) pf[t][ks] = cat8(pack4(sacc[t][2 * ks]), pack4(sacc[t][2 * ks + 1])); }
    __syncthreads();
#pragma unroll
    for (int hf = 0; hf < 2; ++hf) { u32x4 vr[8];
#pragma unroll
        for (int u = 0; u < 8; ++u) { const int p = tid + 512 * (u + 8 * hf), d = p >> 5, c16 = p & 31; vr[u] = *(const u32x4*)(VTg + (size_t)d * 256 + c16 * 8); }
#pragma unroll
        for (int u = 0; u < 8; ++u) { const int p = tid + 512 * (u + 8 * hf), d = p >> 5, c16 = p & 31; *(LAS u32x4*)(L + d * 512 + (((2 * c16) ^ (2 * (d & 15))) << 3)) = vr[u]; } }
    __syncthreads();
    LAS bf16_t* ow = (LAS bf16_t*)(F.lds + 131072 + w * 2048);
#pragma unroll 1
    for (int dg = 0; dg < 4; ++dg) {
        f32x4 oacc1[4];
#pragma unroll
        for (int d4 = 0; d4 < 4; ++d4) { const int dt = 4 * dg + d4; f32x4 o0 = {0.f, 0.f, 0.f, 0.f}, o1 = {0.f, 0.f, 0.f, 0.f}; const int dd = 16 * dt + c; const LAS unsigned char* vrow = L + dd * 512; const int sw = 2 * (dd & 15);
#pragma unroll
            for (int ks = 0; ks < 8; ++ks) { const bf16x8 vf = cat8(*(const LAS u32x2*)(vrow + (((8 * ks + q) ^ sw) << 3)), *(const LAS u32x2*)(vrow + (((8 * ks + 4 + q) ^ sw) << 3)));
                o0 = mfma16(vf, pf[0][ks], o0); o1 = mfma16(vf, pf[1][ks], o1); }
            *(LAS u32x2*)(ow + c * 64 + 16 * d4 + 4 * q) = pack4(o0 * inv[0]); oacc1[d4] = o1 * inv[1]; }
#pragma unroll
        for (int t = 0; t < 2; ++t) {
            u32x4 zz[2];
#pragma unroll
            for (int u = 0; u < 2; ++u) { const int p = lane + 64 * u; zz[u] = *(const u32x4*)(MZ + ((size_t)b * SEQ + 256 * qblk + 32 * w + 16 * t + (p >> 3)) * 1024 + h * 256 + 64 * dg + (p & 7) * 8); }
            if (t == 1) {
#pragma unroll
                for (int d4 = 0; d4 < 4; ++d4) *(LAS u32x2*)(ow + c * 64 + 16 * d4 + 4 * q) = pack4(oacc1[d4]); }
            LDS_WAIT();
#pragma unroll
            for (int u = 0; u < 2; ++u) { const int p = lane + 64 * u, rr = p >> 3, ch = p & 7; const u32x4 pv = *(const LAS u32x4*)(ow + rr * 64 + ch * 8), z = zz[u]; u32x4 wv;
                wv.x = pk2(bf2f(pv.x & 0xffffu) * bf2f(z.x & 0xffffu), bf2f(pv.x >> 16) * bf2f(z.x >> 16)); wv.y = pk2(bf2f(pv.y & 0xffffu) * bf2f(z.y & 0xffffu), bf2f(pv.y >> 16) * bf2f(z.y >> 16));
                wv.z = pk2(bf2f(pv.z & 0xffffu) * bf2f(z.z & 0xffffu), bf2f(pv.z >> 16) * bf2f(z.z >> 16)); wv.w = pk2(bf2f(pv.w & 0xffffu) * bf2f(z.w & 0xffffu), bf2f(pv.w >> 16) * bf2f(z.w >> 16));
                *(u32x4*)(OM + ((size_t)b * SEQ + 256 * qblk + 32 * w + 16 * t + rr) * 1024 + h * 256 + 64 * dg + ch * 8) = wv; }
            LDS_WAIT(); asm volatile("" ::: "memory");
        }
    }
}
__device__ __forceinline__ void p2_attn_prompt(Frame& F, int wk, int nwk) {
    const int gw = wk * NWAVES + F.wave, NGW = nwk * NWAVES, lane = F.lane;
    for (int it = wk; it < 256; it += nwk) { const int qblk = it & 31, bh = it >> 5; mem_wg_item(F, bh >> 2, bh & 3, qblk); }
    __syncthreads();
    { LAS float* BTl = (LAS float*)(F.lds + LDS_BT); const float* BT = (const float*)(F.ws + WS_BTAB); for (int i = F.tid; i < 2048; i += NTHREADS) BTl[i] = BT[i]; }
    __syncthreads();
    for (int it = wk; it < 256; it += nwk) { const int qb = it & 63, bk = it >> 6; swa_wg_item(F, bk >> 1, bk & 1, qb); }
    __syncthreads();
    const bf16_t* SKV = (const bf16_t*)(F.ws + WS_SKV);
    for (int it = gw; it < 256; it += NGW) { const int b = it >> 7, j = it & 127; const bf16_t* pp = SKV + (size_t)(b * SEQ + SEQ - 128 + j) * 256;
        for (int cc = lane; cc < 128; cc += 64) { F.out[O_SKP + ((size_t)b * 128 + j) * 128 + cc] = bf2f(pp[cc]); F.out[O_SVP + ((size_t)b * 128 + j) * 128 + cc] = bf2f(pp[128 + cc]); } }
}
__device__ __forceinline__ void p2_swa_sample(Frame& F, int wk, int nwk) {
    const int gw = wk * NWAVES + F.wave, NGW = nwk * NWAVES, lane = F.lane;
    const bf16_t* SKV = (const bf16_t*)(F.ws + WS_SKV);
    for (int it = gw; it < MS * 2; it += NGW) { const int r = it >> 1, kv = it & 1; swa_wave_item(F, true, r >> 2, r & 3, kv); }
    { const u32x4* s4 = (const u32x4*)(F.ws + WS_OMS); u32x4* d4 = (u32x4*)(F.ws + WS_OM + (size_t)MP * 1024 * 2); for (int i = gw * 64 + lane; i < MS * 1024 / 8; i += NGW * 64) d4[i] = s4[i]; }
    { const int gt = gw * 64 + lane, NT = NGW * 64;
        for (int i = gt; i < 128 * 124 * 32; i += NT) { const int bd = i / (124 * 32), e = i - bd * (124 * 32);
            ((f32x4*)(F.out + O_SKS + (size_t)bd * 16384))[e] = ((const f32x4*)(F.in[I_CSK] + (size_t)bd * 16384 + 512))[e];
            ((f32x4*)(F.out + O_SVS + (size_t)bd * 16384))[e] = ((const f32x4*)(F.in[I_CSV] + (size_t)bd * 16384 + 512))[e]; }
        for (int i = gt; i < 128 * 4 * 128; i += NT) { const int bd = i >> 9, jj = (i >> 7) & 3, cc = i & 127; const bf16_t* pp = SKV + (size_t)(MP + bd * 4 + jj) * 256;
            F.out[O_SKS + ((size_t)bd * 128 + 124 + jj) * 128 + cc] = bf2f(pp[cc]); F.out[O_SVS + ((size_t)bd * 128 + 124 + jj) * 128 + cc] = bf2f(pp[128 + cc]); } }
}
__device__ __forceinline__ void mem_sample_item(Frame& F, int bd, int hp) {
    const int lane = F.lane, w = F.wave, tid = F.tid, hl = lane >> 5, h = 2 * hp + hl, d0 = (lane & 31) * 8;
    const bf16_t* MQ = (const bf16_t*)(F.ws + WS_MQ); const bf16_t* MZ = (const bf16_t*)(F.ws + WS_MZ); bf16_t* OM = (bf16_t*)(F.ws + WS_OM);
    LAS float* lg = (LAS float*)F.lds;
    LAS float* isum = lg + 2048;
    LAS float* po = isum + 8;
    float qr[4][8];
#pragma unroll
    for (int s = 0; s < 4; ++s) { const u32x4 v = *(const u32x4*)(MQ + (size_t)(MP + bd * 4 + s) * 1024 + h * 256 + d0);
        qr[s][0] = bf2f(v.x & 0xffffu); qr[s][1] = bf2f(v.x >> 16); qr[s][2] = bf2f(v.y & 0xffffu); qr[s][3] = bf2f(v.y >> 16);
        qr[s][4] = bf2f(v.z & 0xffffu); qr[s][5] = bf2f(v.z >> 16); qr[s][6] = bf2f(v.w & 0xffffu); qr[s][7] = bf2f(v.w >> 16); }
    const float* Kc = F.in[I_CMK] + ((size_t)bd * 256 * 4 + h) * 256 + d0; const float* Vc = F.in[I_CMV] + ((size_t)bd * 256 * 4 + h) * 256 + d0;
#pragma unroll 4
    for (int i = 0; i < 32; ++i) { const int m = w + 8 * i; const f32x4 k0 = *(const f32x4*)(Kc + (size_t)m * 1024), k1 = *(const f32x4*)(Kc + (size_t)m * 1024 + 4);
        float l[4];
#pragma unroll
        for (int s = 0; s < 4; ++s) { float a = k0.x * qr[s][0] + k0.y * qr[s][1] + k0.z * qr[s][2] + k0.w * qr[s][3] + k1.x * qr[s][4] + k1.y * qr[s][5] + k1.z * qr[s][6] + k1.w * qr[s][7];
#pragma unroll
            for (int o = 1; o < 32; o <<= 1) a += __shfl_xor(a, o);
            l[s] = a * 0.0625f; }
        if ((lane & 31) == 0) {
#pragma unroll
            for (int s = 0; s < 4; ++s) lg[(hl * 4 + s) * 256 + m] = l[s]; } }
    __syncthreads();
    { const int pr = w; float l4[4];
#pragma unroll
        for (int u = 0; u < 4; ++u) l4[u] = lg[pr * 256 + lane + 64 * u];
        const float mx = wave_max(fmaxf(fmaxf(l4[0], l4[1]), fmaxf(l4[2], l4[3]))); float s = 0.f;
#pragma unroll
        for (int u = 0; u < 4; ++u) { l4[u] = __expf(l4[u] - mx); s += l4[u]; lg[pr * 256 + lane + 64 * u] = l4[u]; }
        s = wave_sum(s); if (lane == 0) isum[pr] = 1.f / s; }
    __syncthreads();
    float o[4][8];
#pragma unroll
    for (int s = 0; s < 4; ++s)
#pragma unroll
        for (int j = 0; j < 8; ++j) o[s][j] = 0.f;
#pragma unroll 4
    for (int i = 0; i < 32; ++i) { const int m = w + 8 * i; const f32x4 v0 = *(const f32x4*)(Vc + (size_t)m * 1024), v1 = *(const f32x4*)(Vc + (size_t)m * 1024 + 4);
#pragma unroll
        for (int s = 0; s < 4; ++s) { const float p = lg[(hl * 4 + s) * 256 + m];
            o[s][0] += p * v0.x; o[s][1] += p * v0.y; o[s][2] += p * v0.z; o[s][3] += p * v0.w; o[s][4] += p * v1.x; o[s][5] += p * v1.y; o[s][6] += p * v1.z; o[s][7] += p * v1.w; } }
#pragma unroll
    for (int s = 0; s < 4; ++s) { LAS float* pp = po + ((w * 4 + s) * 512 + hl * 256 + d0);
        *(LAS f32x4*)pp = (f32x4){o[s][0], o[s][1], o[s][2], o[s][3]}; *(LAS f32x4*)(pp + 4) = (f32x4){o[s][4], o[s][5], o[s][6], o[s][7]}; }
    __syncthreads();
#pragma unroll
    for (int u = 0; u < 4; ++u) { const int e = tid + 512 * u, s = e >> 9, cc = e & 511; float a = 0.f;
#pragma unroll
        for (int ww = 0; ww < 8; ++ww) a += po[(ww * 4 + s) * 512 + cc];
        const int hh = 2 * hp + (cc >> 8); const size_t oo = (size_t)(MP + bd * 4 + s) * 1024 + hh * 256 + (cc & 255);
        ((bf16_t*)(F.ws + WS_OMS))[oo - (size_t)MP * 1024] = (bf16_t)f2bf(a * isum[(cc >> 8) * 4 + s] * bf2f(MZ[oo])); }
    __syncthreads();
}

struct SchedP3 {
    int G, c; const unsigned char* ws;
    __device__ __forceinline__ int ntiles(const pg8::Unit&) const { return 1024 / 64; }
    __device__ __forceinline__ bool next(int i, pg8::Unit& u) const {
        if (i < 6) { const int round = i / 3, b = i - round * 3; pg8::tile_of(round * G + c, 64, 8, u.pm, u.pn); u.job = b; return true; }
        if (i == 6 && c < 48) { u.pm = 64 + c / 24; const int rem = c % 24; u.pn = rem / 3; u.job = rem % 3; return true; }
        return false;
    }
    __device__ __forceinline__ void ptrs(const pg8::Unit& u, const char*& A, const char*& B) const {
        A = (const char*)ws + WS_OG + (size_t)u.job * M * 1024 * 2 + (size_t)u.pm * 256 * 1024 * 2;
        B = (const char*)ws + WS_WB + (size_t)u.job * 2048 * 1024 * 2 + (size_t)u.pn * 256 * 1024 * 2;
    }
};
struct EpiP3 {
    unsigned char* ws;
    __device__ __forceinline__ void operator()(const f32x4 (&acc)[2][2][4][2], const pg8::Unit& u, int wr, int wc, int fr, int fq) const {
        const int row0 = u.pm * 256 + wr * 64 + fr, col0 = u.pn * 256 + wc * 32 + 8 * fq, b = u.job;
        const bf16_t* GT = (const bf16_t*)(ws + WS_GATES); bf16_t* MG = (bf16_t*)(ws + WS_MERGED);
        const bool rmw = (b > 0) && (u.pm < 64);
#pragma unroll
        for (int ai = 0; ai < 2; ++ai) {
            u32x4 g[4][2], p[4][2];
#pragma unroll
            for (int m = 0; m < 4; ++m)
#pragma unroll
                for (int bj = 0; bj < 2; ++bj) { const int r = row0 + ai * 128 + m * 16, c = col0 + bj * 128;
                    g[m][bj] = *(const u32x4*)(GT + (size_t)r * 6144 + b * 2048 + c);
                    p[m][bj] = rmw ? *(const u32x4*)(MG + (size_t)r * 2048 + c) : (u32x4){0u, 0u, 0u, 0u}; }
#pragma unroll
            for (int m = 0; m < 4; ++m)
#pragma unroll
                for (int bj = 0; bj < 2; ++bj) { const int r = row0 + ai * 128 + m * 16, c = col0 + bj * 128;
                    const u32x4 gg = g[m][bj], pp = p[m][bj];
                    f32x4 v0 = acc[ai][bj][m][0], v1 = acc[ai][bj][m][1];
                    v0[0] = v0[0] * bf2f(gg.x & 0xffffu) + bf2f(pp.x & 0xffffu); v0[1] = v0[1] * bf2f(gg.x >> 16) + bf2f(pp.x >> 16); v0[2] = v0[2] * bf2f(gg.y & 0xffffu) + bf2f(pp.y & 0xffffu); v0[3] = v0[3] * bf2f(gg.y >> 16) + bf2f(pp.y >> 16);
                    v1[0] = v1[0] * bf2f(gg.z & 0xffffu) + bf2f(pp.z & 0xffffu); v1[1] = v1[1] * bf2f(gg.z >> 16) + bf2f(pp.z >> 16); v1[2] = v1[2] * bf2f(gg.w & 0xffffu) + bf2f(pp.w & 0xffffu); v1[3] = v1[3] * bf2f(gg.w >> 16) + bf2f(pp.w >> 16);
                    u32x4 w; w.x = pg8::cvt_pk_bf16(v0[0], v0[1]); w.y = pg8::cvt_pk_bf16(v0[2], v0[3]); w.z = pg8::cvt_pk_bf16(v1[0], v1[1]); w.w = pg8::cvt_pk_bf16(v1[2], v1[3]);
                    u32x4* mp = u.pm < 64 ? (u32x4*)(MG + (size_t)r * 2048 + c) : (u32x4*)((bf16_t*)(ws + WS_PS) + ((size_t)b * MS + (r - MP)) * 2048 + c);
                    *mp = w; }
        }
    }
};

struct SchedP4 {
    int G, c; const unsigned char* ws;
    __device__ __forceinline__ int ntiles(const pg8::Unit& u) const { return u.job == 0 ? D / 64 : 512 / 64; }
    __device__ __forceinline__ bool next(int i, pg8::Unit& u) const {
        if (i < 2) { pg8::tile_of(i * G + c, 64, 8, u.pm, u.pn); u.job = 0; return true; }
        if (i == 2 && c < 64) { u.pm = 64 + c / 32; const int rem = c % 32; u.pn = rem / 4; u.job = 1 + (rem & 3); return true; }
        return false;
    }
    __device__ __forceinline__ void ptrs(const pg8::Unit& u, const char*& A, const char*& B) const {
        const size_t ko = u.job == 0 ? 0 : (size_t)(u.job - 1) * 512 * 2;
        A = (const char*)ws + WS_MERGED + (size_t)u.pm * 256 * 2048 * 2 + ko; B = (const char*)ws + WS_WO + (size_t)u.pn * 256 * 2048 * 2 + ko;
    }
};
struct EpiP4 {
    unsigned char* ws; float* out; const float* xp; const float* xs;
    __device__ __forceinline__ void operator()(const f32x4 (&acc)[2][2][4][2], const pg8::Unit& u, int wr, int wc, int fr, int fq) const {
        const int row0 = u.pm * 256 + wr * 64 + fr, col0 = u.pn * 256 + wc * 32 + 8 * fq;
        if (u.job != 0) {
#pragma unroll
            for (int ai = 0; ai < 2; ++ai)
#pragma unroll
                for (int m = 0; m < 4; ++m) { const int r = row0 + ai * 128 + m * 16; float* yp = (float*)(ws + WS_YP) + ((size_t)(u.job - 1) * MS + (r - MP)) * D;
#pragma unroll
                    for (int bj = 0; bj < 2; ++bj) { const int c = col0 + bj * 128; *(f32x4*)(yp + c) = acc[ai][bj][m][0]; *(f32x4*)(yp + c + 4) = acc[ai][bj][m][1]; } }
            return;
        }
        bf16_t* DL = (bf16_t*)(ws + WS_DELTA);
#pragma unroll
        for (int ai = 0; ai < 2; ++ai)
#pragma unroll
            for (int m = 0; m < 4; ++m) { bf16_t* dr = DL + (size_t)(row0 + ai * 128 + m * 16) * D + col0;
#pragma unroll
                for (int bj = 0; bj < 2; ++bj) { const f32x4 v0 = acc[ai][bj][m][0], v1 = acc[ai][bj][m][1];
                    u32x4 w; w.x = pg8::cvt_pk_bf16(v0[0], v0[1]); w.y = pg8::cvt_pk_bf16(v0[2], v0[3]); w.z = pg8::cvt_pk_bf16(v1[0], v1[1]); w.w = pg8::cvt_pk_bf16(v1[2], v1[3]);
                    *(u32x4*)(dr + bj * 128) = w; } }
    }
};
__device__ __forceinline__ void p3_combine_sample(Frame& F) {
    const u32x4* ps = (const u32x4*)(F.ws + WS_PS); u32x4* mg = (u32x4*)(F.ws + WS_MERGED + (size_t)MP * 2048 * 2);
    constexpr int NV = MS * 2048 / 8;
    for (int i = F.bid * NTHREADS + F.tid; i < NV; i += F.G * NTHREADS) { const u32x4 a = ps[i], b = ps[NV + i], c = ps[2 * NV + i]; u32x4 o;
        o.x = pk2(bf2f(a.x & 0xffffu) + bf2f(b.x & 0xffffu) + bf2f(c.x & 0xffffu), bf2f(a.x >> 16) + bf2f(b.x >> 16) + bf2f(c.x >> 16));
        o.y = pk2(bf2f(a.y & 0xffffu) + bf2f(b.y & 0xffffu) + bf2f(c.y & 0xffffu), bf2f(a.y >> 16) + bf2f(b.y >> 16) + bf2f(c.y >> 16));
        o.z = pk2(bf2f(a.z & 0xffffu) + bf2f(b.z & 0xffffu) + bf2f(c.z & 0xffffu), bf2f(a.z >> 16) + bf2f(b.z >> 16) + bf2f(c.z >> 16));
        o.w = pk2(bf2f(a.w & 0xffffu) + bf2f(b.w & 0xffffu) + bf2f(c.w & 0xffffu), bf2f(a.w >> 16) + bf2f(b.w >> 16) + bf2f(c.w >> 16));
        mg[i] = o; }
}
__device__ __forceinline__ void p5_final_norm(Frame& F) {
    const int gw = F.bid * NWAVES + F.wave, NGW = F.G * NWAVES, lane = F.lane;
    const f32x4* wn = (const f32x4*)F.in[I_NORMF] + lane;
    for (int r = gw; r < M; r += NGW) {
        f32x4* y = (f32x4*)(F.out + (size_t)r * D) + lane;
        f32x4 v[8]; float s = 0.f;
        if (r >= MP) { const f32x4* xs4 = (const f32x4*)(F.in[I_XS] + (size_t)(r - MP) * D) + lane; const f32x4* yp4 = (const f32x4*)((const float*)(F.ws + WS_YP) + (size_t)(r - MP) * D) + lane;
#pragma unroll
            for (int j = 0; j < 8; ++j) { f32x4 a = xs4[64 * j];
#pragma unroll
                for (int kq = 0; kq < 4; ++kq) a = a + yp4[(size_t)kq * MS * D / 4 + 64 * j];
                v[j] = a; s += (a.x * a.x + a.y * a.y) + (a.z * a.z + a.w * a.w); } }
        else { const f32x4* xp4 = (const f32x4*)(F.in[I_XP] + (size_t)r * D) + lane; const u32x2* dl = (const u32x2*)((const bf16_t*)(F.ws + WS_DELTA) + (size_t)r * D) + lane;
#pragma unroll
            for (int j = 0; j < 8; ++j) { const u32x2 dd = dl[64 * j]; f32x4 a = xp4[64 * j];
                a.x += bf2f(dd.x & 0xffffu); a.y += bf2f(dd.x >> 16); a.z += bf2f(dd.y & 0xffffu); a.w += bf2f(dd.y >> 16);
                v[j] = a; s += (a.x * a.x + a.y * a.y) + (a.z * a.z + a.w * a.w); } }
        const float sc = rsqrtf(wave_sum(s) * (1.f / D) + EPS);
#pragma unroll
        for (int j = 0; j < 8; ++j) { const f32x4 w = wn[64 * j]; f32x4 o = v[j]; o.x *= sc * w.x; o.y *= sc * w.y; o.z *= sc * w.z; o.w *= sc * w.w; y[64 * j] = o; }
    }
}

constexpr int N_PHASES = 10;
__global__ void __launch_bounds__(NTHREADS, 2) hybrid_fwd(Args args) {
    extern __shared__ __attribute__((aligned(16))) unsigned char lds_raw[];
    cg::grid_group grid = cg::this_grid();
    Frame F;
    F.lds = (LAS unsigned char*)lds_raw; F.tid = threadIdx.x; F.lane = F.tid & 63; F.wave = __builtin_amdgcn_readfirstlane(F.tid >> 6);
    F.G = gridDim.x; F.bid = blockIdx.x; F.in = args.in; F.out = args.out; F.ws = args.ws;
    const int lo = args.ph_lo, hi = args.ph_hi;
    if (lo < 0) grid.sync();
    if (F.tid < 64) ((LAS unsigned*)(F.lds + LDS_CTL))[F.tid] = 0u;
    __syncthreads();
    const XcdBarrier bar = xcd_barrier_post((unsigned*)(F.ws + WS_CTL), (volatile LAS unsigned*)(F.lds + LDS_CTL));
#define IN(k) (lo <= (k) && (k) < hi)
#define SEAM(k) do { if (IN(k) && IN((k) + 1)) xcd_barrier(bar); } while (0)
    if (IN(0)) p0_prologue(F);
    SEAM(0);
    if (IN(1)) { SchedP1 S{F.G, F.bid, F.ws, (const unsigned char*)F.out + DO_XN}; EpiP1 E{F.ws, F.out}; pg8::gemm_phase<EpiP1, SchedP1>(F.lds, D, S, E); }
    SEAM(1);
    if (IN(2)) { p2_conv(F); __syncthreads(); for (int it = F.bid; it < 256; it += F.G) mem_sample_item(F, it >> 1, it & 1); }
    SEAM(2);
    if (IN(3)) p2_prep(F);
    SEAM(3);
    if (IN(4)) {
        constexpr int GSPLIT = 1024;
        if (F.bid < 128) { scan_item(F, F.bid & 15, F.bid >> 4); __syncthreads(); p2_gdn_sample(F, F.bid, 128, 0, GSPLIT); }
        else { const int wk = F.bid - 128, nwk = F.G - 128; p2_attn_prompt(F, wk, nwk); __syncthreads(); p2_swa_sample(F, wk, nwk); __syncthreads(); p2_gdn_sample(F, wk, nwk, GSPLIT, 1024); }
    }
    SEAM(4);
    if (IN(5)) { for (int it = F.bid; it < 256; it += F.G) gdn_out_item(F, it); p2_gdn_norm_sample(F); }
    SEAM(5);
    if (IN(6)) { SchedP3 S{F.G, F.bid, F.ws}; EpiP3 E{F.ws}; pg8::gemm_phase<EpiP3, SchedP3>(F.lds, 1024, S, E); }
    SEAM(6);
    if (IN(7)) p3_combine_sample(F);
    SEAM(7);
    if (IN(8)) { SchedP4 S{F.G, F.bid, F.ws}; EpiP4 E{F.ws, F.out, F.in[I_XP], F.in[I_XS]}; pg8::gemm_phase<EpiP4, SchedP4>(F.lds, D, S, E); }
    SEAM(8);
    if (IN(9)) p5_final_norm(F);
#undef IN
#undef SEAM
}

extern "C" void kernel_launch(void* const* d_in, const int* in_sizes, int n_in, void* d_out, int out_size, void* d_ws, size_t ws_size, hipStream_t stream) {
    static int grid = 0;
    if (grid == 0) {
        if (n_in != 22 || out_size != (int)O_END || ws_size < WS_END) { fprintf(stderr, "kernel_launch: unexpected shapes (n_in %d out %d ws %zu need %zu)\n", n_in, out_size, ws_size, (size_t)WS_END); grid = -1; return; }
        int dev = 0, cus = 0, per_cu = 0;
        hipGetDevice(&dev); hipDeviceGetAttribute(&cus, hipDeviceAttributeMultiprocessorCount, dev);
        hipFuncSetAttribute((const void*)hybrid_fwd, hipFuncAttributeMaxDynamicSharedMemorySize, LDS_BYTES);
        hipOccupancyMaxActiveBlocksPerMultiprocessor(&per_cu, (const void*)hybrid_fwd, NTHREADS, LDS_BYTES);
        if (per_cu < 1) { fprintf(stderr, "kernel_launch: occupancy query says %d blocks per CU\n", per_cu); grid = -1; return; }
        grid = cus;
    }
    if (grid < 0) return;
    Args a{};
    for (int i = 0; i < 22; ++i) a.in[i] = (const float*)d_in[i];
    a.out = (float*)d_out; a.ws = (unsigned char*)d_ws;
    if (hipMemsetAsync((char*)d_ws + WS_CTL, 0, XCD_BAR_WORDS * 4, stream) != hipSuccess) { fprintf(stderr, "kernel_launch: hipMemsetAsync failed\n"); return; }
#if MK_N_LAUNCHES == 1
    a.ph_lo = 0; a.ph_hi = N_PHASES;
    void* kargs[] = {&a};
    hipError_t e = hipLaunchCooperativeKernel((const void*)hybrid_fwd, dim3(grid), dim3(NTHREADS), kargs, LDS_BYTES, stream);
    if (e != hipSuccess) fprintf(stderr, "cooperative launch failed: %s (grid %d)\n", hipGetErrorString(e), grid);
#endif
}
```

Before: 1.879 ms.

## Add dynamic GEMM tile scheduling, defer weight transposes, widen split-K, nontemporal streams

Several changes land at once. The input-projection GEMM now takes tiles from per-XCD atomic ticket counters instead of a static schedule, and the grouped-tile width becomes a macro set to 4. The branch and out-weight transposes move from the prologue into the idle GDN-sample blocks of phase 4. The sample-row split-K in phases 3 and 4 is doubled, so the combine and final norm sum 6 and 8 partials. The prologue RMSNorm loop is software-pipelined, and many streaming loads and stores become nontemporal. These aim to cut load imbalance and idle time at phase boundaries, at the cost of atomics overhead, larger partial buffers, and more moving parts.

```diff
diff --git a/kernel.hip b/kernel.hip
--- a/kernel.hip
+++ b/kernel.hip
@@ -45,8 +45,8 @@
 constexpr size_t WS_NEGW = WS_OG, WS_SN = WS_WIN, WS_OMS = WS_MEMN, WS_DELTA = WS_QKV;
 constexpr size_t WS_UT = WS_END0, WS_ATT = WS_UT + al((size_t)2048 * 128 * 64 * 2), WS_GC = WS_ATT + al((size_t)2048 * 64 * 64 * 2), WS_DEC = WS_GC + al((size_t)MP * 8 * 4),
                  WS_GT = WS_DEC + al((size_t)2048 * 64 * 4), WS_MVT = WS_GT + al(2048 * 4), WS_VTS = WS_MVT + al((size_t)2 * 4 * 256 * 256 * 2), WS_SSQ = WS_VTS + al((size_t)2 * 2 * 64 * SEQ * 2 + 4096), WS_SSK = WS_SSQ + al((size_t)MP * 8 * 4), WS_END = WS_SSK + al((size_t)MP * 8 * 4);
-constexpr size_t WS_PS = WS_UT, WS_YP = WS_UT + (size_t)3 * MS * 2048 * 2;
-static_assert((size_t)3 * MS * 2048 * 2 + (size_t)4 * MS * 2048 * 4 <= (size_t)2048 * 128 * 64 * 2, "PS/YP fit in UT");
+constexpr size_t WS_PS = WS_UT, WS_YP = WS_UT;
+static_assert((size_t)6 * MS * 2048 * 2 <= (size_t)2048 * 128 * 64 * 2 && (size_t)8 * MS * 2048 * 4 <= (size_t)2048 * 128 * 64 * 2, "PS/YP fit in UT");
 static_assert(WS_OM + (size_t)M * 1024 * 2 <= WS_GZ && WS_MERGED + (size_t)M * 2048 * 2 <= WS_MQ, "overlays");
 static_assert((size_t)2048 * 64 * 128 * 2 <= (size_t)MP * 1024 * 2 && WS_SN + (size_t)2048 * 128 * 128 * 2 <= WS_QKV, "overlays 2");
 static_assert(WS_END <= 670000000, "workspace budget");
@@ -75,13 +75,34 @@
 __device__ __forceinline__ float siluf_(float x) { return x * __builtin_amdgcn_rcpf(1.f + __expf(-x)); }
 #define LDS_WAIT() asm volatile("s_waitcnt lgkmcnt(0)" ::: "memory")
 
+#ifndef WGM_P1
+#define WGM_P1 4
+#endif
+#ifndef WGM_P3
+#define WGM_P3 4
+#endif
+#ifndef WGM_P4
+#define WGM_P4 4
+#endif
+#ifndef P0_NSKIP
+#define P0_NSKIP 3
+#endif
+#ifndef GSPLIT_V
+#define GSPLIT_V 1024
+#endif
+#ifndef ALIGN_P3
+#define ALIGN_P3 false
+#endif
+#ifndef ALIGN_P4
+#define ALIGN_P4 false
+#endif
 namespace pg8 {
-constexpr int BM = 256, BK = 64, HALF = 128, HTB = HALF * BK * 2, STAGE_BYTES = 8 * HTB, NXCD = 8, WGM = 8;
+constexpr int BM = 256, BK = 64, HALF = 128, HTB = HALF * BK * 2, STAGE_BYTES = 8 * HTB, NXCD = 8;
 __host__ __device__ __forceinline__ int lds_byte(int r, int c) { const int st = (r >> 4) * 2 + (c >> 5), rr = r & 15, cc = c & 31, ob = rr * 64 + cc * 2; return st * 1024 + (ob ^ (((ob >> 9) & 1) << 5)); }
 __host__ __device__ __forceinline__ void stage_rc(int b, int& R, int& C) { const int st = b / 1024, sb = b % 1024, swz = sb ^ (((sb >> 9) & 1) << 5); R = (st >> 1) * 16 + swz / 64; C = (st & 1) * 32 + (swz % 64) / 2; }
 __host__ __device__ __forceinline__ int perm32(int rho) { const int n = rho >> 4, i = rho & 15; return 8 * (i >> 2) + 4 * n + (i & 3); }
 struct Unit { int pm, pn, job; };
-__device__ __forceinline__ void tile_of(int L, int nM, int nN, int& pm, int& pn) {
+__device__ __forceinline__ void tile_of(int L, int nM, int nN, int& pm, int& pn, const int WGM) {
     const int nwg = nM * nN; int wgid = L;
     { const int q = nwg / NXCD, r = nwg % NXCD, xcd = wgid % NXCD, off = wgid / NXCD; wgid = (xcd < r ? xcd * (q + 1) : r * (q + 1) + (xcd - r) * q) + off; }
     const int nig = WGM * nN, gid = wgid / nig, fm = gid * WGM, gsz = (nM - fm) < WGM ? (nM - fm) : WGM;
@@ -113,7 +134,16 @@
 #define PG8_BAR __builtin_amdgcn_s_barrier()
 #define PG8_SCHED __builtin_amdgcn_sched_barrier(0)
     Unit cur, nxt; int ui = 0;
-    if (!S.next(0, cur)) return;
+    volatile LAS unsigned* tslot = (volatile LAS unsigned*)(lds + 2 * STAGE_BYTES / 2 + 0);
+    unsigned tk_next = 0u, tk_async = 0u;
+    if constexpr (Sched::DYN) {
+        if (!S.unit_of(S.first(), cur)) return;
+        if (tid == 0) { tslot[1] = atomicAdd(S.ctr, 1u); }
+        __syncthreads();
+        tk_next = tslot[1];
+    } else {
+        if (!S.next(0, cur)) return;
+    }
     f32x4 acc[2][2][4][2];
 #pragma unroll
     for (int a = 0; a < 2; ++a)
@@ -131,7 +161,11 @@
     PG8_STAGE(PG8_SB(1, 0), cB + kstep, voffB); PG8_STAGE(PG8_SA(1, 0), cA + kstep, voffA); PG8_STAGE(PG8_SB(1, 1), cB + hstep + kstep, voffB);
     PG8_WAIT_V(6); PG8_BAR;
     for (;;) {
-        const bool has_next = S.next(ui + 1, nxt);
+        bool has_next;
+        if constexpr (Sched::DYN) {
+            has_next = S.unit_of(S.from_ticket(tk_next), nxt);
+            if (tid == 0) asm volatile("global_atomic_add %0, %1, %2, off sc0" : "=v"(tk_async) : "v"(S.ctr), "v"(1u) : "memory");
+        } else has_next = S.next(ui + 1, nxt);
         const char* nA = cA; const char* nB = cB; if (has_next) S.ptrs(nxt, nA, nB);
         const int nt = S.ntiles(cur);
         for (int t = 0; t < nt; t += 2) {
@@ -148,9 +182,11 @@
             PG8_LDA(At, 1, 1); PG8_STAGE(PG8_SB(1, 0), b3, voffB); PG8_STAGE(PG8_SB(1, 1), b3 + hstep, voffB); PG8_STAGE(PG8_SA(1, 0), a3, voffA);
             PG8_WAIT_V(8); PG8_WAIT_L(0); PG8_BAR; PG8_MMA(1, 0, At, B0); PG8_MMA(1, 1, At, B1); PG8_BAR; PG8_SCHED;
         }
+        if constexpr (Sched::DYN) { if (tid == 0) { tslot[ui & 1] = tk_async; PG8_WAIT_L(0); } }
         if constexpr (ALIGN_EPI) { if (wr == 0) PG8_BAR; }
         E(acc, cur, wr, wc, fr, fq);
         if (!has_next) break;
+        if constexpr (Sched::DYN) tk_next = tslot[ui & 1];
 #pragma unroll
         for (int a = 0; a < 2; ++a)
 #pragma unroll
@@ -256,7 +292,7 @@
     const int sc = WINMAP ? win_src_col(dj) : dj;
     f32x4 v[32];
 #pragma unroll
-    for (int i = 0; i < 32; ++i) { const int kk = 2 * i + (lane >> 5); v[i] = sc >= 0 ? *(const f32x4*)(W + (size_t)(k0 + kk) * Nsrc + sc) : (f32x4){0.f, 0.f, 0.f, 0.f}; }
+    for (int i = 0; i < 32; ++i) { const int kk = 2 * i + (lane >> 5); v[i] = sc >= 0 ? __builtin_nontemporal_load((const f32x4*)(W + (size_t)(k0 + kk) * Nsrc + sc)) : (f32x4){0.f, 0.f, 0.f, 0.f}; }
 #pragma unroll
     for (int i = 0; i < 32; ++i) { const int kk = 2 * i + (lane >> 5); LAS unsigned* d = (LAS unsigned*)(scr + kk * TP + 4 * (lane & 31)); d[0] = pk2(v[i].x, v[i].y); d[1] = pk2(v[i].z, v[i].w); }
     LDS_WAIT(); asm volatile("" ::: "memory");
@@ -283,38 +319,80 @@
     int large = 16 + (int)(logf((float)n / 16.f) / 2.0794415416798357f * 16.f);
     return large < 31 ? large : 31;
 }
+__device__ __forceinline__ void late_weight_items(Frame& F, int wk, int nwk) {
+    LAS bf16_t* scr = (LAS bf16_t*)(F.lds + F.wave * 16896);
+    constexpr int I_BR = 16 * 16, I_OUT = 32 * 16;
+    bf16_t* WBT = (bf16_t*)(F.ws + WS_WB); bf16_t* WOT = (bf16_t*)(F.ws + WS_WO);
+    for (int it = wk * NWAVES + F.wave; it < 3 * I_BR + I_OUT; it += nwk * NWAVES) {
+        int r = it;
+        if (r < 3 * I_BR) { const int b = r / I_BR, q = r % I_BR; p0_transpose_item<false>(F.in[I_WBR] + (size_t)b * 1024 * 2048, 1024, 2048, WBT + (size_t)b * 2048 * 1024, scr, q / 16, q % 16, F.lane); continue; } r -= 3 * I_BR;
+        p0_transpose_item<false>(F.in[I_WOUT], D, 2048, WOT, scr, r / 16, r % 16, F.lane);
+    }
+}
 __device__ __forceinline__ void p0_prologue(Frame& F) {
     LAS bf16_t* scr = (LAS bf16_t*)(F.lds + F.wave * 16896);
     const int gw = F.bid * NWAVES + F.wave, NGW = F.G * NWAVES;
     constexpr int I_IN = 32 * (NIN / 128), I_MKV = 32 * 16, I_BR = 16 * 16, I_OUT = 32 * 16;
-    constexpr int NITEMS = I_IN + I_MKV + 3 * I_BR + I_OUT;
-    bf16_t* WINT = (bf16_t*)(F.ws + WS_WIN); bf16_t* WMKVT = (bf16_t*)(F.ws + WS_WMKV); bf16_t* WBT = (bf16_t*)(F.ws + WS_WB); bf16_t* WOT = (bf16_t*)(F.ws + WS_WO);
+    constexpr int NITEMS = I_IN + I_MKV;
+    (void)I_BR; (void)I_OUT;
+    bf16_t* WINT = (bf16_t*)(F.ws + WS_WIN); bf16_t* WMKVT = (bf16_t*)(F.ws + WS_WMKV);
     for (int it = gw; it < NITEMS; it += NGW) {
         int r = it;
         if (r < I_IN) { p0_transpose_item<true>(F.in[I_WIN], D, IN_COLS, WINT, scr, r / (NIN / 128), r % (NIN / 128), F.lane); continue; } r -= I_IN;
-        if (r < I_MKV) { p0_transpose_item<false>(F.in[I_WMKV], D, 2048, WMKVT, scr, r / 16, r % 16, F.lane); continue; } r -= I_MKV;
-        if (r < 3 * I_BR) { const int b = r / I_BR, q = r % I_BR; p0_transpose_item<false>(F.in[I_WBR] + (size_t)b * 1024 * 2048, 1024, 2048, WBT + (size_t)b * 2048 * 1024, scr, q / 16, q % 16, F.lane); continue; } r -= 3 * I_BR;
-        p0_transpose_item<false>(F.in[I_WOUT], D, 2048, WOT, scr, r / 16, r % 16, F.lane);
+        p0_transpose_item<false>(F.in[I_WMKV], D, 2048, WMKVT, scr, r / 16, r % 16, F.lane);
     }
     bf16_t* XN = (bf16_t*)((unsigned char*)F.out + DO_XN); bf16_t* MEMN = (bf16_t*)(F.ws + WS_MEMN);
-    for (int m = gw; m < M + 512; m += NGW) {
-        if (m < MP) rms_row_to_bf16(F.in[I_XP] + (size_t)m * D, F.in[I_NORM_IN], XN + (size_t)m * D, F.lane);
-        else if (m < M) rms_row_to_bf16(F.in[I_XS] + (size_t)(m - MP) * D, F.in[I_NORM_IN], XN + (size_t)m * D, F.lane);
-        else rms_row_to_bf16(F.in[I_MEMP] + (size_t)(m - M) * D, F.in[I_NORM_MEM], MEMN + (size_t)(m - M) * D, F.lane);
+    {
+        const int extra = NITEMS % NGW, nlate = NGW - extra, RA = P0_NSKIP * nlate, nA = gw >= extra ? P0_NSKIP : 0, lane = F.lane;
+        const float* xpp = F.in[I_XP]; const float* xsp = F.in[I_XS]; const float* mpp = F.in[I_MEMP];
+        asm volatile("" : "+s"(xpp), "+s"(xsp), "+s"(mpp));
+#define P0_ROW_OF(j) ((j) < nA ? (gw - extra) + (j) * nlate : RA + gw + ((j) - nA) * NGW)
+#define P0_SRC(m) ((m) < MP ? xpp + (size_t)(m) * D : (m) < M ? xsp + (size_t)((m) - MP) * D : mpp + (size_t)((m) - M) * D)
+        f32x4 v[8];
+        int m = P0_ROW_OF(0);
+        if (m < M + 512) { const f32x4* xr = (const f32x4*)P0_SRC(m) + lane;
+#pragma unroll
+            for (int j = 0; j < 8; ++j) v[j] = __builtin_nontemporal_load(xr + 64 * j); }
+#pragma unroll 1
+        for (int jr = 0; m < M + 512; ++jr) {
+            float s = 0.f;
+#pragma unroll
+            for (int j = 0; j < 8; ++j) s += (v[j].x * v[j].x + v[j].y * v[j].y) + (v[j].z * v[j].z + v[j].w * v[j].w);
+            const int mn = P0_ROW_OF(jr + 1);
+            f32x4 nv[8];
+            if (mn < M + 512) { const f32x4* xr = (const f32x4*)P0_SRC(mn) + lane;
+#pragma unroll
+                for (int j = 0; j < 8; ++j) nv[j] = __builtin_nontemporal_load(xr + 64 * j); }
+            const float r = rsqrtf(wave_sum(s) * (1.f / D) + EPS);
+            const f32x4* wr = (const f32x4*)(m < M ? F.in[I_NORM_IN] : F.in[I_NORM_MEM]) + lane;
+            unsigned long long* o8 = (unsigned long long*)(m < M ? XN + (size_t)m * D : MEMN + (size_t)(m - M) * D) + lane;
+#pragma unroll
+            for (int j = 0; j < 8; ++j) { const f32x4 ww = wr[64 * j];
+                o8[64 * j] = (unsigned long long)pk2(v[j].x * r * ww.x, v[j].y * r * ww.y) | ((unsigned long long)pk2(v[j].z * r * ww.z, v[j].w * r * ww.w) << 32); }
+#pragma unroll
+            for (int j = 0; j < 8; ++j) v[j] = nv[j];
+            m = mn;
+        }
+#undef P0_ROW_OF
+#undef P0_SRC
     }
     float* BT = (float*)(F.ws + WS_BTAB);
     for (int i = F.bid * NTHREADS + F.tid; i < 16 * 128; i += F.G * NTHREADS) { const int h = i >> 7, dist = i & 127; BT[i] = F.in[I_RELB][t5_bucket(dist) * 16 + h]; }
 }
 
 struct SchedP1 {
-    int G, c; const unsigned char* ws; const unsigned char* xn;
+    int G, c; const unsigned char* ws; const unsigned char* xn; unsigned* ctr;
+    static constexpr bool DYN = true;
     __device__ __forceinline__ int ntiles(const pg8::Unit&) const { return D / 64; }
     static constexpr int NM = M / 256, NN = NIN / 256, NU0 = NM * NN, NU = NU0 + 16;
-    __device__ __forceinline__ bool next(int i, pg8::Unit& u) const {
-        const long L = (long)i * G + c; if (L >= NU) return false;
-        if (L < NU0) { pg8::tile_of((int)L, NM, NN, u.pm, u.pn); u.job = 0; } else { const int q = (int)L - NU0; u.pm = q >> 3; u.pn = q & 7; u.job = 1; }
+    __device__ __forceinline__ bool unit_of(long L, pg8::Unit& u) const {
+        if (L >= NU) return false;
+        if (L < 16) { u.pm = (int)L >> 3; u.pn = (int)L & 7; u.job = 1; } else { pg8::tile_of((int)L - 16, NM, NN, u.pm, u.pn, WGM_P1); u.job = 0; }
         return true;
     }
+    __device__ __forceinline__ long first() const { return c; }
+    __device__ __forceinline__ long from_ticket(unsigned t) const { const int x = c & 7; return ((long)t + (G - x + 7) / 8) * 8 + x; }
+    __device__ __forceinline__ bool next(int i, pg8::Unit& u) const { return unit_of((long)i * G + c, u); }
     __device__ __forceinline__ void ptrs(const pg8::Unit& u, const char*& A, const char*& B) const {
         const size_t tstep = (size_t)256 * D * 2;
         if (u.job == 0) { A = (const char*)xn + (size_t)u.pm * tstep; B = (const char*)ws + WS_WIN + (size_t)u.pn * tstep; }
@@ -374,7 +452,7 @@
 #pragma unroll
                         for (int j = 0; j < 4; ++j) { v0[j] = sigmoidf_(v0[j]); v1[j] = sigmoidf_(v1[j]); } }
                     u32x4 w; w.x = pg8::cvt_pk_bf16(v0[0], v0[1]); w.y = pg8::cvt_pk_bf16(v0[2], v0[3]); w.z = pg8::cvt_pk_bf16(v1[0], v1[1]); w.w = pg8::cvt_pk_bf16(v1[2], v1[3]);
-                    *(u32x4*)(rowp + bj * 128) = w;
+                    __builtin_nontemporal_store(w, (u32x4*)(rowp + bj * 128));
                     if (pn == 56 && bj == 1) { const int r = row0 + ai * 128 + m * 16;
                         if (r < MP) { bf16_t* vt = (bf16_t*)(ws + WS_VTS) + ((size_t)((r >> 13) * 2 + (cin >> 6)) * 64 + (cin & 63)) * SEQ + (r & (SEQ - 1));
                             vt[0] = (bf16_t)(w.x & 0xffffu); vt[SEQ] = (bf16_t)(w.x >> 16); vt[2 * SEQ] = (bf16_t)(w.y & 0xffffu); vt[3 * SEQ] = (bf16_t)(w.y >> 16);
@@ -694,7 +772,7 @@
     LAS float* redqk = red + 2 * 2 * 4 * 128;
     float S[32];
 #pragma unroll
-    for (int i = 0; i < 32; ++i) S[i] = S0 ? S0[(size_t)(32 * dkq + i) * 128 + dvc] : 0.f;
+    for (int i = 0; i < 32; ++i) S[i] = S0 ? __builtin_nontemporal_load(S0 + (size_t)(32 * dkq + i) * 128 + dvc) : 0.f;
     int buf = 0;
     for (int t0 = 0; t0 < L; t0 += TB) {
         const int nb = (L - t0) < TB ? (L - t0) : TB;
@@ -724,7 +802,7 @@
         }
     }
 #pragma unroll
-    for (int i = 0; i < 32; ++i) Sout[(size_t)(32 * dkq + i) * 128 + dvc] = S[i];
+    for (int i = 0; i < 32; ++i) __builtin_nontemporal_store(S[i], Sout + (size_t)(32 * dkq + i) * 128 + dvc);
     __syncthreads();
 }
 __device__ __forceinline__ void p2_gdn_sample(Frame& F, int wk, int nwk, int lo, int hi) {
@@ -1080,8 +1158,8 @@
     { const u32x4* s4 = (const u32x4*)(F.ws + WS_OMS); u32x4* d4 = (u32x4*)(F.ws + WS_OM + (size_t)MP * 1024 * 2); for (int i = gw * 64 + lane; i < MS * 1024 / 8; i += NGW * 64) d4[i] = s4[i]; }
     { const int gt = gw * 64 + lane, NT = NGW * 64;
         for (int i = gt; i < 128 * 124 * 32; i += NT) { const int bd = i / (124 * 32), e = i - bd * (124 * 32);
-            ((f32x4*)(F.out + O_SKS + (size_t)bd * 16384))[e] = ((const f32x4*)(F.in[I_CSK] + (size_t)bd * 16384 + 512))[e];
-            ((f32x4*)(F.out + O_SVS + (size_t)bd * 16384))[e] = ((const f32x4*)(F.in[I_CSV] + (size_t)bd * 16384 + 512))[e]; }
+            __builtin_nontemporal_store(__builtin_nontemporal_load((const f32x4*)(F.in[I_CSK] + (size_t)bd * 16384 + 512) + e), (f32x4*)(F.out + O_SKS + (size_t)bd * 16384) + e);
+            __builtin_nontemporal_store(__builtin_nontemporal_load((const f32x4*)(F.in[I_CSV] + (size_t)bd * 16384 + 512) + e), (f32x4*)(F.out + O_SVS + (size_t)bd * 16384) + e); }
         for (int i = gt; i < 128 * 4 * 128; i += NT) { const int bd = i >> 9, jj = (i >> 7) & 3, cc = i & 127; const bf16_t* pp = SKV + (size_t)(MP + bd * 4 + jj) * 256;
             F.out[O_SKS + ((size_t)bd * 128 + 124 + jj) * 128 + cc] = bf2f(pp[cc]); F.out[O_SVS + ((size_t)bd * 128 + 124 + jj) * 128 + cc] = bf2f(pp[128 + cc]); } }
 }
@@ -1098,7 +1176,7 @@
         qr[s][4] = bf2f(v.z & 0xffffu); qr[s][5] = bf2f(v.z >> 16); qr[s][6] = bf2f(v.w & 0xffffu); qr[s][7] = bf2f(v.w >> 16); }
     const float* Kc = F.in[I_CMK] + ((size_t)bd * 256 * 4 + h) * 256 + d0; const float* Vc = F.in[I_CMV] + ((size_t)bd * 256 * 4 + h) * 256 + d0;
 #pragma unroll 4
-    for (int i = 0; i < 32; ++i) { const int m = w + 8 * i; const f32x4 k0 = *(const f32x4*)(Kc + (size_t)m * 1024), k1 = *(const f32x4*)(Kc + (size_t)m * 1024 + 4);
+    for (int i = 0; i < 32; ++i) { const int m = w + 8 * i; const f32x4 k0 = __builtin_nontemporal_load((const f32x4*)(Kc + (size_t)m * 1024)), k1 = __builtin_nontemporal_load((const f32x4*)(Kc + (size_t)m * 1024 + 4));
         float l[4];
 #pragma unroll
         for (int s = 0; s < 4; ++s) { float a = k0.x * qr[s][0] + k0.y * qr[s][1] + k0.z * qr[s][2] + k0.w * qr[s][3] + k1.x * qr[s][4] + k1.y * qr[s][5] + k1.z * qr[s][6] + k1.w * qr[s][7];
@@ -1123,7 +1201,7 @@
 #pragma unroll
         for (int j = 0; j < 8; ++j) o[s][j] = 0.f;
 #pragma unroll 4
-    for (int i = 0; i < 32; ++i) { const int m = w + 8 * i; const f32x4 v0 = *(const f32x4*)(Vc + (size_t)m * 1024), v1 = *(const f32x4*)(Vc + (size_t)m * 1024 + 4);
+    for (int i = 0; i < 32; ++i) { const int m = w + 8 * i; const f32x4 v0 = __builtin_nontemporal_load((const f32x4*)(Vc + (size_t)m * 1024)), v1 = __builtin_nontemporal_load((const f32x4*)(Vc + (size_t)m * 1024 + 4));
 #pragma unroll
         for (int s = 0; s < 4; ++s) { const float p = lg[(hl * 4 + s) * 256 + m];
             o[s][0] += p * v0.x; o[s][1] += p * v0.y; o[s][2] += p * v0.z; o[s][3] += p * v0.w; o[s][4] += p * v1.x; o[s][5] += p * v1.y; o[s][6] += p * v1.z; o[s][7] += p * v1.w; } }
@@ -1142,21 +1220,23 @@
 
 struct SchedP3 {
     int G, c; const unsigned char* ws;
-    __device__ __forceinline__ int ntiles(const pg8::Unit&) const { return 1024 / 64; }
+    static constexpr bool DYN = false;
+    __device__ __forceinline__ int ntiles(const pg8::Unit& u) const { return u.pm < 64 ? 1024 / 64 : 512 / 64; }
     __device__ __forceinline__ bool next(int i, pg8::Unit& u) const {
-        if (i < 6) { const int round = i / 3, b = i - round * 3; pg8::tile_of(round * G + c, 64, 8, u.pm, u.pn); u.job = b; return true; }
-        if (i == 6 && c < 48) { u.pm = 64 + c / 24; const int rem = c % 24; u.pn = rem / 3; u.job = rem % 3; return true; }
+        if (i < 6) { const int round = i / 3, b = i - round * 3; pg8::tile_of(round * G + c, 64, 8, u.pm, u.pn, WGM_P3); u.job = b; return true; }
+        if (i == 6 && c < 96) { u.pm = 64 + c / 48; const int rem = c % 48; u.pn = rem / 6; u.job = rem % 6; return true; }
         return false;
     }
     __device__ __forceinline__ void ptrs(const pg8::Unit& u, const char*& A, const char*& B) const {
-        A = (const char*)ws + WS_OG + (size_t)u.job * M * 1024 * 2 + (size_t)u.pm * 256 * 1024 * 2;
-        B = (const char*)ws + WS_WB + (size_t)u.job * 2048 * 1024 * 2 + (size_t)u.pn * 256 * 1024 * 2;
+        const int b = u.job % 3; const size_t ko = (size_t)(u.job / 3) * 512 * 2;
+        A = (const char*)ws + WS_OG + (size_t)b * M * 1024 * 2 + (size_t)u.pm * 256 * 1024 * 2 + ko;
+        B = (const char*)ws + WS_WB + (size_t)b * 2048 * 1024 * 2 + (size_t)u.pn * 256 * 1024 * 2 + ko;
     }
 };
 struct EpiP3 {
     unsigned char* ws;
     __device__ __forceinline__ void operator()(const f32x4 (&acc)[2][2][4][2], const pg8::Unit& u, int wr, int wc, int fr, int fq) const {
-        const int row0 = u.pm * 256 + wr * 64 + fr, col0 = u.pn * 256 + wc * 32 + 8 * fq, b = u.job;
+        const int row0 = u.pm * 256 + wr * 64 + fr, col0 = u.pn * 256 + wc * 32 + 8 * fq, b = u.job % 3;
         const bf16_t* GT = (const bf16_t*)(ws + WS_GATES); bf16_t* MG = (bf16_t*)(ws + WS_MERGED);
         const bool rmw = (b > 0) && (u.pm < 64);
 #pragma unroll
@@ -1177,7 +1257,7 @@
                     v0[0] = v0[0] * bf2f(gg.x & 0xffffu) + bf2f(pp.x & 0xffffu); v0[1] = v0[1] * bf2f(gg.x >> 16) + bf2f(pp.x >> 16); v0[2] = v0[2] * bf2f(gg.y & 0xffffu) + bf2f(pp.y & 0xffffu); v0[3] = v0[3] * bf2f(gg.y >> 16) + bf2f(pp.y >> 16);
                     v1[0] = v1[0] * bf2f(gg.z & 0xffffu) + bf2f(pp.z & 0xffffu); v1[1] = v1[1] * bf2f(gg.z >> 16) + bf2f(pp.z >> 16); v1[2] = v1[2] * bf2f(gg.w & 0xffffu) + bf2f(pp.w & 0xffffu); v1[3] = v1[3] * bf2f(gg.w >> 16) + bf2f(pp.w >> 16);
                     u32x4 w; w.x = pg8::cvt_pk_bf16(v0[0], v0[1]); w.y = pg8::cvt_pk_bf16(v0[2], v0[3]); w.z = pg8::cvt_pk_bf16(v1[0], v1[1]); w.w = pg8::cvt_pk_bf16(v1[2], v1[3]);
-                    u32x4* mp = u.pm < 64 ? (u32x4*)(MG + (size_t)r * 2048 + c) : (u32x4*)((bf16_t*)(ws + WS_PS) + ((size_t)b * MS + (r - MP)) * 2048 + c);
+                    u32x4* mp = u.pm < 64 ? (u32x4*)(MG + (size_t)r * 2048 + c) : (u32x4*)((bf16_t*)(ws + WS_PS) + ((size_t)u.job * MS + (r - MP)) * 2048 + c);
                     *mp = w; }
         }
     }
@@ -1185,14 +1265,15 @@
 
 struct SchedP4 {
     int G, c; const unsigned char* ws;
-    __device__ __forceinline__ int ntiles(const pg8::Unit& u) const { return u.job == 0 ? D / 64 : 512 / 64; }
+    static constexpr bool DYN = false;
+    __device__ __forceinline__ int ntiles(const pg8::Unit& u) const { return u.job == 0 ? D / 64 : 256 / 64; }
     __device__ __forceinline__ bool next(int i, pg8::Unit& u) const {
-        if (i < 2) { pg8::tile_of(i * G + c, 64, 8, u.pm, u.pn); u.job = 0; return true; }
-        if (i == 2 && c < 64) { u.pm = 64 + c / 32; const int rem = c % 32; u.pn = rem / 4; u.job = 1 + (rem & 3); return true; }
+        if (i < 2) { pg8::tile_of(i * G + c, 64, 8, u.pm, u.pn, WGM_P4); u.job = 0; return true; }
+        if (i == 2 && c < 128) { u.pm = 64 + c / 64; const int rem = c % 64; u.pn = rem / 8; u.job = 1 + (rem & 7); return true; }
         return false;
     }
     __device__ __forceinline__ void ptrs(const pg8::Unit& u, const char*& A, const char*& B) const {
-        const size_t ko = u.job == 0 ? 0 : (size_t)(u.job - 1) * 512 * 2;
+        const size_t ko = u.job == 0 ? 0 : (size_t)(u.job - 1) * 256 * 2;
         A = (const char*)ws + WS_MERGED + (size_t)u.pm * 256 * 2048 * 2 + ko; B = (const char*)ws + WS_WO + (size_t)u.pn * 256 * 2048 * 2 + ko;
     }
 };
@@ -1223,11 +1304,17 @@
 __device__ __forceinline__ void p3_combine_sample(Frame& F) {
     const u32x4* ps = (const u32x4*)(F.ws + WS_PS); u32x4* mg = (u32x4*)(F.ws + WS_MERGED + (size_t)MP * 2048 * 2);
     constexpr int NV = MS * 2048 / 8;
-    for (int i = F.bid * NTHREADS + F.tid; i < NV; i += F.G * NTHREADS) { const u32x4 a = ps[i], b = ps[NV + i], c = ps[2 * NV + i]; u32x4 o;
-        o.x = pk2(bf2f(a.x & 0xffffu) + bf2f(b.x & 0xffffu) + bf2f(c.x & 0xffffu), bf2f(a.x >> 16) + bf2f(b.x >> 16) + bf2f(c.x >> 16));
-        o.y = pk2(bf2f(a.y & 0xffffu) + bf2f(b.y & 0xffffu) + bf2f(c.y & 0xffffu), bf2f(a.y >> 16) + bf2f(b.y >> 16) + bf2f(c.y >> 16));
-        o.z = pk2(bf2f(a.z & 0xffffu) + bf2f(b.z & 0xffffu) + bf2f(c.z & 0xffffu), bf2f(a.z >> 16) + bf2f(b.z >> 16) + bf2f(c.z >> 16));
-        o.w = pk2(bf2f(a.w & 0xffffu) + bf2f(b.w & 0xffffu) + bf2f(c.w & 0xffffu), bf2f(a.w >> 16) + bf2f(b.w >> 16) + bf2f(c.w >> 16));
+    for (int i = F.bid * NTHREADS + F.tid; i < NV; i += F.G * NTHREADS) {
+        u32x4 a[6];
+#pragma unroll
+        for (int k = 0; k < 6; ++k) a[k] = ps[(size_t)k * NV + i];
+        float s[8];
+#pragma unroll
+        for (int e = 0; e < 8; ++e) s[e] = 0.f;
+#pragma unroll
+        for (int k = 0; k < 6; ++k) { s[0] += bf2f(a[k].x & 0xffffu); s[1] += bf2f(a[k].x >> 16); s[2] += bf2f(a[k].y & 0xffffu); s[3] += bf2f(a[k].y >> 16);
+            s[4] += bf2f(a[k].z & 0xffffu); s[5] += bf2f(a[k].z >> 16); s[6] += bf2f(a[k].w & 0xffffu); s[7] += bf2f(a[k].w >> 16); }
+        u32x4 o; o.x = pk2(s[0], s[1]); o.y = pk2(s[2], s[3]); o.z = pk2(s[4], s[5]); o.w = pk2(s[6], s[7]);
         mg[i] = o; }
 }
 __device__ __forceinline__ void p5_final_norm(Frame& F) {
@@ -1240,11 +1327,11 @@
 #pragma unroll
             for (int j = 0; j < 8; ++j) { f32x4 a = xs4[64 * j];
 #pragma unroll
-                for (int kq = 0; kq < 4; ++kq) a = a + yp4[(size_t)kq * MS * D / 4 + 64 * j];
+                for (int kq = 0; kq < 8; ++kq) a = a + yp4[(size_t)kq * MS * D / 4 + 64 * j];
                 v[j] = a; s += (a.x * a.x + a.y * a.y) + (a.z * a.z + a.w * a.w); } }
         else { const f32x4* xp4 = (const f32x4*)(F.in[I_XP] + (size_t)r * D) + lane; const u32x2* dl = (const u32x2*)((const bf16_t*)(F.ws + WS_DELTA) + (size_t)r * D) + lane;
 #pragma unroll
-            for (int j = 0; j < 8; ++j) { const u32x2 dd = dl[64 * j]; f32x4 a = xp4[64 * j];
+            for (int j = 0; j < 8; ++j) { const u32x2 dd = __builtin_nontemporal_load(dl + 64 * j); f32x4 a = __builtin_nontemporal_load(xp4 + 64 * j);
                 a.x += bf2f(dd.x & 0xffffu); a.y += bf2f(dd.x >> 16); a.z += bf2f(dd.y & 0xffffu); a.w += bf2f(dd.y >> 16);
                 v[j] = a; s += (a.x * a.x + a.y * a.y) + (a.z * a.z + a.w * a.w); } }
         const float sc = rsqrtf(wave_sum(s) * (1.f / D) + EPS);
@@ -1269,25 +1356,25 @@
 #define SEAM(k) do { if (IN(k) && IN((k) + 1)) xcd_barrier(bar); } while (0)
     if (IN(0)) p0_prologue(F);
     SEAM(0);
-    if (IN(1)) { SchedP1 S{F.G, F.bid, F.ws, (const unsigned char*)F.out + DO_XN}; EpiP1 E{F.ws, F.out}; pg8::gemm_phase<EpiP1, SchedP1>(F.lds, D, S, E); }
+    if (IN(1)) { SchedP1 S{F.G, F.bid, F.ws, (const unsigned char*)F.out + DO_XN, (unsigned*)(F.ws + WS_CTL + 16384) + (F.bid & 7) * 16}; EpiP1 E{F.ws, F.out}; pg8::gemm_phase<EpiP1, SchedP1>(F.lds, D, S, E); }
     SEAM(1);
     if (IN(2)) { p2_conv(F); __syncthreads(); for (int it = F.bid; it < 256; it += F.G) mem_sample_item(F, it >> 1, it & 1); }
     SEAM(2);
     if (IN(3)) p2_prep(F);
     SEAM(3);
     if (IN(4)) {
-        constexpr int GSPLIT = 1024;
-        if (F.bid < 128) { scan_item(F, F.bid & 15, F.bid >> 4); __syncthreads(); p2_gdn_sample(F, F.bid, 128, 0, GSPLIT); }
+        constexpr int GSPLIT = GSPLIT_V;
+        if (F.bid < 128) { scan_item(F, F.bid & 15, F.bid >> 4); __syncthreads(); p2_gdn_sample(F, F.bid, 128, 0, GSPLIT); __syncthreads(); late_weight_items(F, F.bid, 128); }
         else { const int wk = F.bid - 128, nwk = F.G - 128; p2_attn_prompt(F, wk, nwk); __syncthreads(); p2_swa_sample(F, wk, nwk); __syncthreads(); p2_gdn_sample(F, wk, nwk, GSPLIT, 1024); }
     }
     SEAM(4);
     if (IN(5)) { for (int it = F.bid; it < 256; it += F.G) gdn_out_item(F, it); p2_gdn_norm_sample(F); }
     SEAM(5);
-    if (IN(6)) { SchedP3 S{F.G, F.bid, F.ws}; EpiP3 E{F.ws}; pg8::gemm_phase<EpiP3, SchedP3>(F.lds, 1024, S, E); }
+    if (IN(6)) { SchedP3 S{F.G, F.bid, F.ws}; EpiP3 E{F.ws}; pg8::gemm_phase<EpiP3, SchedP3, ALIGN_P3>(F.lds, 1024, S, E); }
     SEAM(6);
     if (IN(7)) p3_combine_sample(F);
     SEAM(7);
-    if (IN(8)) { SchedP4 S{F.G, F.bid, F.ws}; EpiP4 E{F.ws, F.out, F.in[I_XP], F.in[I_XS]}; pg8::gemm_phase<EpiP4, SchedP4>(F.lds, D, S, E); }
+    if (IN(8)) { SchedP4 S{F.G, F.bid, F.ws}; EpiP4 E{F.ws, F.out, F.in[I_XP], F.in[I_XS]}; pg8::gemm_phase<EpiP4, SchedP4, ALIGN_P4>(F.lds, D, S, E); }
     SEAM(8);
     if (IN(9)) p5_final_norm(F);
 #undef IN
@@ -1309,7 +1396,7 @@
     Args a{};
     for (int i = 0; i < 22; ++i) a.in[i] = (const float*)d_in[i];
     a.out = (float*)d_out; a.ws = (unsigned char*)d_ws;
-    if (hipMemsetAsync((char*)d_ws + WS_CTL, 0, XCD_BAR_WORDS * 4, stream) != hipSuccess) { fprintf(stderr, "kernel_launch: hipMemsetAsync failed\n"); return; }
+    if (hipMemsetAsync((char*)d_ws + WS_CTL, 0, 16384 + 4096, stream) != hipSuccess) { fprintf(stderr, "kernel_launch: hipMemsetAsync failed\n"); return; }
 #if MK_N_LAUNCHES == 1
     a.ph_lo = 0; a.ph_hi = N_PHASES;
     void* kargs[] = {&a};
```

Result: faster. 1.785 ms, median of 2 (-5.0%).
